# Optimization experiments

Measured on AMD Instinct MI355X. Metric: run time of the kernel, lower is better.

## Reference

```python
"""Two-layer bidirectional hybrid encoder trunk with post-norm DeepNorm residuals.

Each layer runs one combined input projection. Its output columns are partitioned between two
parallel head groups that read the same residual-stream input:
  group A: multi-head latent attention (low-rank q / kv compression with RMS-normed latents,
           decoupled rotary key shared by all heads), dense bidirectional, swept in 128-query blocks;
  group B: windowed grouped-query attention (|i - j| <= 128) with a learned per-head sink logit,
           full-head-dim rotary, computed on banded 128-blocks.
Each group output is RMS-normalised, the groups are concatenated and passed through one output
projection, then x <- LN(alpha * x + mixer(x)).
The channel mixer is a dense SwiGLU on even layers and a top-2-of-8 expert SwiGLU on odd layers,
then x <- LN(alpha * x + ffn(x)).

Input  x: (BATCH, SEQ, D_MODEL) float32.   Output: (BATCH, SEQ, D_MODEL).
"""
import jax
import jax.numpy as jnp
from jax import lax

D_MODEL = 2048
BATCH = 1
SEQ = 16384
DEPTH = 2

MLA_HEADS = D_MODEL // 256
MLA_NOPE_DIM = 128
MLA_ROPE_DIM = 64
MLA_V_DIM = 128
Q_LORA = D_MODEL // 4
KV_LORA = D_MODEL // 8
SWA_HEADS = D_MODEL // 256
SWA_KV_HEADS = SWA_HEADS // 4
SWA_HEAD_DIM = 128
WINDOW = 128
Q_BLOCK = 128
ROPE_THETA = 10000.0
MLA_OUT = MLA_HEADS * MLA_V_DIM
SWA_OUT = SWA_HEADS * SWA_HEAD_DIM
D_MIX = MLA_OUT + SWA_OUT
C_Q_END = Q_LORA
C_KV_END = C_Q_END + KV_LORA
K_PE_END = C_KV_END + MLA_ROPE_DIM
Q_S_END = K_PE_END + SWA_HEADS * SWA_HEAD_DIM
K_S_END = Q_S_END + SWA_KV_HEADS * SWA_HEAD_DIM
IN_COLS = K_S_END + SWA_KV_HEADS * SWA_HEAD_DIM
D_FF_DENSE = 5632
N_EXPERTS = 8
TOP_K = 2
D_FF_EXPERT = 7168
MOE_BLOCK = 512
N_DENSE = (DEPTH + 1) // 2
N_MOE = DEPTH // 2
ALPHA = (2 * DEPTH) ** 0.25
BETA = (8 * DEPTH) ** -0.25
LN_EPS = 1e-5
RMS_EPS = 1e-6
NEG_INF = -1e30


def layer_norm(x, g, b):
    xf = x.astype(jnp.float32)
    mu = jnp.mean(xf, axis=-1, keepdims=True)
    var = jnp.mean(jnp.square(xf - mu), axis=-1, keepdims=True)
    y = (xf - mu) * lax.rsqrt(var + LN_EPS) * g.astype(jnp.float32) + b.astype(jnp.float32)
    return y.astype(x.dtype)


def rms_norm(x, g):
    xf = x.astype(jnp.float32)
    y = xf * lax.rsqrt(jnp.mean(jnp.square(xf), axis=-1, keepdims=True) + RMS_EPS) * g.astype(jnp.float32)
    return y.astype(x.dtype)


def rope_tables(seq, dim):
    inv_freq = ROPE_THETA ** (-jnp.arange(0, dim, 2, dtype=jnp.float32) / dim)
    ang = jnp.arange(seq, dtype=jnp.float32)[:, None] * inv_freq[None, :]
    return jnp.cos(ang), jnp.sin(ang)


def apply_rope(t, cos, sin):
    tf = t.astype(jnp.float32)
    t1, t2 = jnp.split(tf, 2, axis=-1)
    c = cos[None, :, None, :]
    s = sin[None, :, None, :]
    return jnp.concatenate([t1 * c - t2 * s, t2 * c + t1 * s], axis=-1).astype(t.dtype)


def mla_attention(q_nope, q_pe, k_nope, k_pe, v):
    B, S, H, _ = q_nope.shape
    nb = S // Q_BLOCK
    scale = (MLA_NOPE_DIM + MLA_ROPE_DIM) ** -0.5
    qn = q_nope.reshape(B, nb, Q_BLOCK, H, MLA_NOPE_DIM).transpose(1, 0, 2, 3, 4)
    qp = q_pe.reshape(B, nb, Q_BLOCK, H, MLA_ROPE_DIM).transpose(1, 0, 2, 3, 4)

    def one_block(args):
        qn_b, qp_b = args
        s = (jnp.einsum('bqhd,bkhd->bhqk', qn_b, k_nope, preferred_element_type=jnp.float32)
             + jnp.einsum('bqhr,bkr->bhqk', qp_b, k_pe, preferred_element_type=jnp.float32)) * scale
        p = jax.nn.softmax(s, axis=-1).astype(v.dtype)
        return jnp.einsum('bhqk,bkhv->bqhv', p, v)

    o = lax.map(one_block, (qn, qp))
    return o.transpose(1, 0, 2, 3, 4).reshape(B, S, H, MLA_V_DIM)


def windowed_sink_gqa(q, k, v, sink):
    B, S, Hq, D = q.shape
    Hkv = k.shape[2]
    G = Hq // Hkv
    nb = S // Q_BLOCK
    qb = q.reshape(B, nb, Q_BLOCK, Hkv, G, D)
    pad = ((0, 0), (Q_BLOCK, Q_BLOCK), (0, 0), (0, 0))
    kp = jnp.pad(k, pad).reshape(B, nb + 2, Q_BLOCK, Hkv, D)
    vp = jnp.pad(v, pad).reshape(B, nb + 2, Q_BLOCK, Hkv, D)
    kb = jnp.concatenate([kp[:, :-2], kp[:, 1:-1], kp[:, 2:]], axis=2)
    vb = jnp.concatenate([vp[:, :-2], vp[:, 1:-1], vp[:, 2:]], axis=2)
    blk = jnp.arange(nb)[:, None] * Q_BLOCK
    qpos = blk + jnp.arange(Q_BLOCK)[None, :]
    kpos = blk - Q_BLOCK + jnp.arange(3 * Q_BLOCK)[None, :]
    mask = ((jnp.abs(qpos[:, :, None] - kpos[:, None, :]) <= WINDOW)
            & (kpos[:, None, :] >= 0) & (kpos[:, None, :] < S))
    s = jnp.einsum('bnqhgd,bnkhd->bnhgqk', qb, kb, preferred_element_type=jnp.float32) * (D ** -0.5)
    s = jnp.where(mask[None, :, None, None, :, :], s, NEG_INF)
    sink_f = sink.astype(jnp.float32).reshape(Hkv, G)[None, None, :, :, None, None]
    m = jnp.maximum(jnp.max(s, axis=-1, keepdims=True), sink_f)
    e = jnp.exp(s - m)
    p = (e / (jnp.sum(e, axis=-1, keepdims=True) + jnp.exp(sink_f - m))).astype(v.dtype)
    o = jnp.einsum('bnhgqk,bnkhd->bnqhgd', p, vb)
    return o.reshape(B, S, Hq, D)


def token_mixer(x, w_in, g_cq, w_qb, g_ckv, w_kvb, sink, g_out_mla, g_out_swa, w_out,
                cos_m, sin_m, cos_s, sin_s):
    B, S, _ = x.shape
    proj = x @ w_in
    c_q, c_kv, k_pe, q_s, k_s, v_s = jnp.split(
        proj, [C_Q_END, C_KV_END, K_PE_END, Q_S_END, K_S_END], axis=-1)
    q = (rms_norm(c_q, g_cq) @ w_qb).reshape(B, S, MLA_HEADS, MLA_NOPE_DIM + MLA_ROPE_DIM)
    q_nope = q[..., :MLA_NOPE_DIM]
    q_pe = apply_rope(q[..., MLA_NOPE_DIM:], cos_m, sin_m)
    kv = (rms_norm(c_kv, g_ckv) @ w_kvb).reshape(B, S, MLA_HEADS, MLA_NOPE_DIM + MLA_V_DIM)
    k_nope = kv[..., :MLA_NOPE_DIM]
    v_m = kv[..., MLA_NOPE_DIM:]
    k_pe = apply_rope(k_pe[:, :, None, :], cos_m, sin_m)[:, :, 0, :]
    o_mla = mla_attention(q_nope, q_pe, k_nope, k_pe, v_m).reshape(B, S, MLA_OUT)
    q_s = apply_rope(q_s.reshape(B, S, SWA_HEADS, SWA_HEAD_DIM), cos_s, sin_s)
    k_s = apply_rope(k_s.reshape(B, S, SWA_KV_HEADS, SWA_HEAD_DIM), cos_s, sin_s)
    v_s = v_s.reshape(B, S, SWA_KV_HEADS, SWA_HEAD_DIM)
    o_swa = windowed_sink_gqa(q_s, k_s, v_s, sink).reshape(B, S, SWA_OUT)
    merged = jnp.concatenate([rms_norm(o_mla, g_out_mla), rms_norm(o_swa, g_out_swa)], axis=-1)
    return merged @ w_out


def swiglu(x, wg, wu, wd):
    return (jax.nn.silu(x @ wg) * (x @ wu)) @ wd


def moe_swiglu(x, w_router, wg, wu, wd):
    B, S, D = x.shape
    N = B * S
    NK = N * TOP_K
    xf = x.reshape(N, D)
    logits = (xf @ w_router).astype(jnp.float32)
    top_l, top_e = lax.top_k(logits, TOP_K)
    gates = jax.nn.softmax(top_l, axis=-1).astype(x.dtype)
    flat_e = top_e.reshape(-1)
    flat_tok = jnp.repeat(jnp.arange(N, dtype=jnp.int32), TOP_K)
    flat_g = gates.reshape(-1)
    order = jnp.argsort(flat_e)
    se, stok, sg = flat_e[order], flat_tok[order], flat_g[order]
    counts = jnp.bincount(flat_e, length=N_EXPERTS)
    offs = jnp.cumsum(counts) - counts
    padded = (counts + MOE_BLOCK - 1) // MOE_BLOCK * MOE_BLOCK
    pad_end = jnp.cumsum(padded)
    pad_offs = pad_end - padded
    dest = pad_offs[se] + jnp.arange(NK, dtype=jnp.int32) - offs[se]
    cap = -(-NK // MOE_BLOCK) * MOE_BLOCK + N_EXPERTS * MOE_BLOCK
    n_blk = cap // MOE_BLOCK
    tok_buf = jnp.zeros((cap,), jnp.int32).at[dest].set(stok)
    gate_buf = jnp.zeros((cap,), x.dtype).at[dest].set(sg)
    blk_e = jnp.minimum(jnp.searchsorted(pad_end, jnp.arange(n_blk) * MOE_BLOCK, side='right'),
                        N_EXPERTS - 1).astype(jnp.int32)
    xs = xf[tok_buf].reshape(n_blk, MOE_BLOCK, D)

    def expert_block(args):
        xb, e = args
        return (jax.nn.silu(xb @ wg[e]) * (xb @ wu[e])) @ wd[e]

    ys = lax.map(expert_block, (xs, blk_e)).reshape(cap, D)
    out = jnp.zeros((N, D), x.dtype).at[tok_buf].add(ys * gate_buf[:, None])
    return out.reshape(B, S, D)


def setup_inputs(seed: int = 0) -> dict:
    key = jax.random.key(seed)
    ks = jax.random.split(key, 24)

    def nrm(k, shape, scale):
        return jax.random.normal(k, shape, jnp.float32) * scale

    def gain(k, shape):
        return 1.0 + 0.02 * jax.random.normal(k, shape, jnp.float32)

    x = jax.random.normal(ks[0], (BATCH, SEQ, D_MODEL), jnp.float32)
    v_cols = SWA_KV_HEADS * SWA_HEAD_DIM
    in_scale = jnp.concatenate([jnp.ones((IN_COLS - v_cols,), jnp.float32),
                                jnp.full((v_cols,), BETA, jnp.float32)])
    w_in = nrm(ks[1], (DEPTH, D_MODEL, IN_COLS), D_MODEL ** -0.5) * in_scale
    g_cq = gain(ks[2], (DEPTH, Q_LORA))
    w_qb = nrm(ks[3], (DEPTH, Q_LORA, MLA_HEADS * (MLA_NOPE_DIM + MLA_ROPE_DIM)), Q_LORA ** -0.5)
    g_ckv = gain(ks[4], (DEPTH, KV_LORA))
    kv_scale = jnp.tile(jnp.concatenate([jnp.ones((MLA_NOPE_DIM,), jnp.float32),
                                         jnp.full((MLA_V_DIM,), BETA, jnp.float32)]), MLA_HEADS)
    w_kvb = nrm(ks[5], (DEPTH, KV_LORA, MLA_HEADS * (MLA_NOPE_DIM + MLA_V_DIM)), KV_LORA ** -0.5) * kv_scale
    sink = nrm(ks[6], (DEPTH, SWA_HEADS), 0.5)
    g_out_mla = gain(ks[7], (DEPTH, MLA_OUT))
    g_out_swa = gain(ks[8], (DEPTH, SWA_OUT))
    w_out = nrm(ks[9], (DEPTH, D_MIX, D_MODEL), D_MIX ** -0.5 * BETA)
    ln1_g = gain(ks[10], (DEPTH, D_MODEL))
    ln1_b = nrm(ks[11], (DEPTH, D_MODEL), 0.02)
    dense_wg = nrm(ks[12], (N_DENSE, D_MODEL, D_FF_DENSE), D_MODEL ** -0.5 * BETA)
    dense_wu = nrm(ks[13], (N_DENSE, D_MODEL, D_FF_DENSE), D_MODEL ** -0.5 * BETA)
    dense_wd = nrm(ks[14], (N_DENSE, D_FF_DENSE, D_MODEL), D_FF_DENSE ** -0.5 * BETA)
    router_w = nrm(ks[15], (N_MOE, D_MODEL, N_EXPERTS), D_MODEL ** -0.5)
    moe_wg = nrm(ks[16], (N_MOE, N_EXPERTS, D_MODEL, D_FF_EXPERT), D_MODEL ** -0.5 * BETA)
    moe_wu = nrm(ks[17], (N_MOE, N_EXPERTS, D_MODEL, D_FF_EXPERT), D_MODEL ** -0.5 * BETA)
    moe_wd = nrm(ks[18], (N_MOE, N_EXPERTS, D_FF_EXPERT, D_MODEL), D_FF_EXPERT ** -0.5 * BETA)
    ln2_g = gain(ks[19], (DEPTH, D_MODEL))
    ln2_b = nrm(ks[20], (DEPTH, D_MODEL), 0.02)
    return {'x': x, 'w_in': w_in, 'g_cq': g_cq, 'w_qb': w_qb, 'g_ckv': g_ckv, 'w_kvb': w_kvb,
            'sink': sink, 'g_out_mla': g_out_mla, 'g_out_swa': g_out_swa, 'w_out': w_out,
            'ln1_g': ln1_g, 'ln1_b': ln1_b, 'dense_wg': dense_wg, 'dense_wu': dense_wu,
            'dense_wd': dense_wd, 'router_w': router_w, 'moe_wg': moe_wg, 'moe_wu': moe_wu,
            'moe_wd': moe_wd, 'ln2_g': ln2_g, 'ln2_b': ln2_b}


def reference(x, w_in, g_cq, w_qb, g_ckv, w_kvb, sink, g_out_mla, g_out_swa, w_out,
              ln1_g, ln1_b, dense_wg, dense_wu, dense_wd, router_w, moe_wg, moe_wu, moe_wd,
              ln2_g, ln2_b):
    S = x.shape[1]
    cos_m, sin_m = rope_tables(S, MLA_ROPE_DIM)
    cos_s, sin_s = rope_tables(S, SWA_HEAD_DIM)
    for l in range(DEPTH):
        mix = token_mixer(x, w_in[l], g_cq[l], w_qb[l], g_ckv[l], w_kvb[l], sink[l],
                          g_out_mla[l], g_out_swa[l], w_out[l], cos_m, sin_m, cos_s, sin_s)
        x = layer_norm(ALPHA * x + mix, ln1_g[l], ln1_b[l])
        j = l // 2
        if l % 2 == 0:
            ffn = swiglu(x, dense_wg[j], dense_wu[j], dense_wd[j])
        else:
            ffn = moe_swiglu(x, router_w[j], moe_wg[j], moe_wu[j], moe_wd[j])
        x = layer_norm(ALPHA * x + ffn, ln2_g[l], ln2_b[l])
    return x
```

## Files before the change

kernel.hip:

```cpp
#include <hip/hip_runtime.h>
#include <cstdio>
#include <cstdint>

#define LAS __attribute__((address_space(3)))
#define GAS __attribute__((address_space(1)))
typedef unsigned short bf16_t;
typedef short bf16x8 __attribute__((ext_vector_type(8)));
typedef short s16x4 __attribute__((ext_vector_type(4)));
typedef float f32x4 __attribute__((ext_vector_type(4)));
typedef float f32x16 __attribute__((ext_vector_type(16)));
typedef unsigned u32x4 __attribute__((ext_vector_type(4)));
typedef unsigned u32x2 __attribute__((ext_vector_type(2)));

constexpr int S = 16384, D = 2048, DEPTH = 2;
constexpr int IN_COLS = 2368, IN_PAD = 2560, QCOLS = 1536, KVCOLS = 2048, QLORA = 512, KVLORA = 256;
constexpr int FF = 5632, FFE = 7168, NE = 8;
constexpr int MOE_ROWS = 34816;
constexpr float ALPHA = 1.41421356237309515f, LN_EPS = 1e-5f, RMS_EPS = 1e-6f;
constexpr float SCALE_MLA = 0.07216878364870322f, SCALE_SWA = 0.08838834764831845f;

__device__ __forceinline__ unsigned cvt_pk_bf16(float lo, float hi) { unsigned r; asm volatile("v_cvt_pk_bf16_f32 %0, %1, %2" : "=v"(r) : "v"(lo), "v"(hi)); return r; }

__device__ __forceinline__ unsigned pk_fp8x4(float a, float b, float c, float d) { int w = 0; w = __builtin_amdgcn_cvt_pk_fp8_f32(a, b, w, false); w = __builtin_amdgcn_cvt_pk_fp8_f32(c, d, w, true); return (unsigned)w; }
typedef int v6i32 __attribute__((ext_vector_type(6)));
typedef unsigned u32x6 __attribute__((ext_vector_type(6)));
__device__ __forceinline__ u32x6 mx6_block(const f32x16 lo, const f32x16 hi, unsigned& sb) {
    float am = 0.f;
#pragma unroll
    for (int i = 0; i < 16; ++i) am = fmaxf(am, fmaxf(fabsf(lo[i]), fabsf(hi[i])));
    const unsigned bits = __float_as_uint(am);
    int e = (int)((bits >> 23) & 255u) - 126 - (((bits & 0x7fffffu) <= 0x700000u) ? 3 : 2);
    e = e < -120 ? -120 : e;
    const float scale = __uint_as_float((unsigned)(e + 127) << 23);
    sb = (unsigned)(e + 127) * 0x01010101u;
    u32x6 q;
    asm("v_cvt_scalef32_2xpk16_fp6_f32 %0, %1, %2, %3" : "=&v"(q) : "v"(lo), "v"(hi), "v"(scale));
    return q;
}
constexpr float X8_SCALE = 4.f, W8UP_SCALE = 64.f, W8DN_SCALE = 128.f, H8_SCALE = 16.f;
__device__ __forceinline__ int tid_opaque() { int t = threadIdx.x; asm volatile("" : "+v"(t)); return t; }

constexpr size_t MiB = 1u << 20;
constexpr size_t WS_CTL = 0, CTL_ZERO_BYTES = 1 * MiB;
constexpr size_t WS_COSM = 1 * MiB, WS_SINM = 3 * MiB, WS_COSS = 5 * MiB, WS_SINS = 9 * MiB;
constexpr size_t WS_PARTQ = 13 * MiB, WS_PARTKV = 14 * MiB, WS_PARTO = 15 * MiB;
constexpr size_t WS_SEL = 16 * MiB, WS_GATE = WS_SEL + 128 * 1024, WS_DEST = WS_GATE + 128 * 1024, WS_WGCNT = WS_DEST + 128 * 1024, WS_MOEMETA = WS_WGCNT + 32 * 1024, WS_ST1 = WS_MOEMETA + 4096, WS_ST2 = WS_ST1 + 128 * 1024;
constexpr size_t WS_W = 17 * MiB;
constexpr size_t SZ_WIN = (size_t)IN_PAD * D * 2, SZ_WQ = (size_t)QCOLS * QLORA * 2, SZ_WKV = (size_t)KVCOLS * KVLORA * 2, SZ_WOUT = (size_t)D * D * 2;
constexpr size_t WS_WIN = WS_W, WS_WQ = WS_WIN + 2 * SZ_WIN, WS_WKV = WS_WQ + 2 * SZ_WQ, WS_WOUT = WS_WKV + 2 * SZ_WKV;
constexpr size_t WS_WGU = WS_WOUT + 2 * SZ_WOUT, WS_WD = WS_WGU + (size_t)2 * FF * D, WS_WMGU = WS_WD + (size_t)D * FF;
constexpr size_t WS_WMD = WS_WMGU + (size_t)NE * 2 * FFE * D, WS_XA = WS_WMD + (size_t)NE * D * FFE;
constexpr size_t WS_XB = WS_XA + (size_t)S * D * 4, WS_X8 = WS_XB + (size_t)S * D * 2, WS_SCR = WS_X8 + (size_t)S * D;
constexpr size_t WS_CQ = WS_SCR, WS_CKV = WS_CQ + (size_t)S * 512 * 2, WS_KPE = WS_CKV + (size_t)S * 256 * 2, WS_QS = WS_KPE + (size_t)S * 64 * 2;
constexpr size_t WS_KS = WS_QS + (size_t)S * 1024 * 2, WS_VS = WS_KS + (size_t)S * 256 * 2, WS_Q = WS_VS + (size_t)S * 256 * 2, WS_KV = WS_Q + (size_t)S * QCOLS * 2;
constexpr size_t WS_OBUF = WS_KV + (size_t)S * KVCOLS * 2, WS_ATT_END = WS_OBUF + (size_t)S * D * 2;
constexpr size_t WS_XS = WS_SCR, WS_H = WS_XS + (size_t)MOE_ROWS * D * 2, WS_END0 = WS_H + (size_t)MOE_ROWS * FFE, WS_END = WS_END0 > WS_ATT_END ? WS_END0 : WS_ATT_END;
constexpr size_t WS_YP = (WS_END + 255) / 256 * 256, WS_END2 = WS_YP + (size_t)7 * 128 * 65536 * 2;
constexpr size_t WS_TAILMAP = WS_CTL + 512 * 1024;
static_assert(WS_H + (size_t)S * FF <= WS_END, "scratch union");
static_assert(WS_WIN % 256 == 0 && WS_XA % 256 == 0 && WS_H % 256 == 0 && WS_Q % 256 == 0, "alignment");
constexpr int CW_TMO = 0, CW_BAR = 4096;

#define XB_TMO      128
#define XB_XCNT(j)  (256  + 64 * (j))
#define XB_XSUB(j)  (1280 + 64 * (j))
#define XB_XGEN(j)  (2304 + 64 * (j))
#define XB_TOP      3328
#define XB_TOPGEN   3392
#define XCD_BAR_WORDS 3456
#define XB_SPIN_CAP (1u << 18)
__device__ __forceinline__ unsigned xb_ld(unsigned* p)              { return __hip_atomic_load(p, __ATOMIC_RELAXED, __HIP_MEMORY_SCOPE_AGENT); }
__device__ __forceinline__ unsigned xb_add(unsigned* p, unsigned v) { return __hip_atomic_fetch_add(p, v, __ATOMIC_RELAXED, __HIP_MEMORY_SCOPE_AGENT); }
__device__ __forceinline__ unsigned xb_xcc_id() { return (unsigned)__builtin_amdgcn_s_getreg((3 << 11) | 20) & 0xFu; }
#define XB_SPIN(cond, bar) do { unsigned _sp = 0; while (cond) { __builtin_amdgcn_s_sleep(1); \
    if ((++_sp & 255u) == 0u) { if (xb_ld(&(bar)[XB_TMO])) break; if (_sp > XB_SPIN_CAP) { atomicAdd(&(bar)[XB_TMO], 1u); break; } } } } while (0)
struct XcdBarrier { unsigned* bar; unsigned x; volatile LAS unsigned* st; };
__device__ __forceinline__ XcdBarrier xcd_barrier_post(unsigned* bar, volatile LAS unsigned* st) {
    XcdBarrier b; b.bar = bar; b.x = xb_xcc_id(); b.st = st;
    if (threadIdx.x == 0) (void)xb_add(&bar[XB_XCNT(b.x)], 1u);
    return b;
}
__device__ __forceinline__ void xcd_barrier_complete(unsigned* bar, unsigned x, unsigned& nloc, unsigned& nx) {
    const unsigned G = gridDim.x * gridDim.y * gridDim.z;
    unsigned sum, cnt, mine, sp = 0u;
    for (;;) {
        sum = 0u; cnt = 0u; mine = 0u;
#pragma unroll
        for (unsigned j = 0; j < 16; ++j) { const unsigned c = xb_ld(&bar[XB_XCNT(j)]); sum += c; cnt += (c > 0u) ? 1u : 0u; mine = (j == x) ? c : mine; }
        if (sum == G) break;
        __builtin_amdgcn_s_sleep(1);
        if ((++sp & 255u) == 0u) { if (xb_ld(&bar[XB_TMO])) break; if (sp > XB_SPIN_CAP) { atomicAdd(&bar[XB_TMO], 1u); break; } }
    }
    nloc = mine > 0u ? mine : 1u; nx = cnt > 0u ? cnt : 1u;
}
__device__ __forceinline__ void xcd_barrier(const XcdBarrier& b) {
    asm volatile("s_waitcnt vmcnt(0)" ::: "memory");
    __syncthreads();
    if (threadIdx.x == 0) {
        unsigned* bar = b.bar;
        __builtin_amdgcn_s_waitcnt(0);
        unsigned nloc = b.st[0], nx = b.st[1];
        if (nloc == 0u) { xcd_barrier_complete(bar, b.x, nloc, nx); b.st[0] = nloc; b.st[1] = nx; }
        const unsigned old = xb_add(&bar[XB_XSUB(b.x)], 1u);
        const unsigned gen = old / nloc;
        if (old + 1u == (gen + 1u) * nloc) {
            __builtin_amdgcn_fence(__ATOMIC_RELEASE, "agent");
            asm volatile("s_waitcnt vmcnt(0)" ::: "memory");
            const unsigned og = xb_add(&bar[XB_TOP], 1u);
            const unsigned tg = og / nx;
            if (og + 1u == (tg + 1u) * nx) xb_add(&bar[XB_TOPGEN], 1u);
            else XB_SPIN(xb_ld(&bar[XB_TOPGEN]) == tg, bar);
            __builtin_amdgcn_fence(__ATOMIC_ACQUIRE, "agent");
            xb_add(&bar[XB_XGEN(b.x)], 1u);
            asm volatile("s_waitcnt vmcnt(0)" ::: "memory");
        } else {
            XB_SPIN(xb_ld(&bar[XB_XGEN(b.x)]) == gen, bar);
            __builtin_amdgcn_fence(__ATOMIC_ACQUIRE, "agent");
            asm volatile("s_waitcnt vmcnt(0)" ::: "memory");
        }
    }
    __syncthreads();
}

namespace pg8 {
constexpr int BM = 256, BK = 64, HALF = 128, HTB = HALF * BK * 2, STAGE_BYTES = 8 * HTB, NXCD = 8, WGM = 8;
__host__ __device__ __forceinline__ int lds_byte(int r, int c) { const int st = (r >> 4) * 2 + (c >> 5), rr = r & 15, cc = c & 31, ob = rr * 64 + cc * 2; return st * 1024 + (ob ^ (((ob >> 9) & 1) << 5)); }
__host__ __device__ __forceinline__ void stage_rc(int b, int& R, int& C) { const int st = b / 1024, sb = b % 1024, swz = sb ^ (((sb >> 9) & 1) << 5); R = (st >> 1) * 16 + swz / 64; C = (st & 1) * 32 + (swz % 64) / 2; }
__host__ __device__ __forceinline__ int perm32(int rho) { const int n = rho >> 4, i = rho & 15; return 8 * (i >> 2) + 4 * n + (i & 3); }
struct Unit { int pm, pn, aux, kx; };
struct Gemm { const bf16_t* A; const bf16_t* Bt; int K; };
struct StaticOrder {
    static constexpr bool KSPLIT = false;
    int nM, nN, nwg, G, c;
    __device__ void init(int M, int N, int G_, int c_) { nM = M / BM; nN = N / BM; nwg = nM * nN; G = G_; c = c_; }
    __device__ bool next(int i, Unit& u) const {
        const long L = (long)i * G + c; if (L >= nwg) return false;
        int wgid = (int)L; { const int q = nwg / NXCD, r = nwg % NXCD, xcd = wgid % NXCD, off = wgid / NXCD; wgid = (xcd < r ? xcd * (q + 1) : r * (q + 1) + (xcd - r) * q) + off; }
        const int nig = WGM * nN, gid = wgid / nig, fm = gid * WGM, gsz = (nM - fm) < WGM ? (nM - fm) : WGM;
        u.pm = fm + ((wgid % nig) % gsz); u.pn = (wgid % nig) / gsz; u.aux = u.pn; return true;
    }
};
struct MoeOrder {
    static constexpr bool KSPLIT = false;
    int pb[9], NT, G, c, nwg;
    __device__ __forceinline__ bool next(int i, Unit& u) const { return at((long)i * G + c, u); }
    __device__ __forceinline__ bool at(long L, Unit& u) const {
        if (L >= nwg) return false;
        int wgid = (int)L; { const int q = nwg / NXCD, r = nwg % NXCD, xcd = wgid % NXCD, off = wgid / NXCD; wgid = (xcd < r ? xcd * (q + 1) : r * (q + 1) + (xcd - r) * q) + off; }
        int e = 0;
#pragma unroll
        for (int k = 1; k < 8; ++k) e += (wgid >= pb[k] * NT) ? 1 : 0;
        int pbe = pb[0], pbn = pb[1];
#pragma unroll
        for (int k = 1; k < 8; ++k) { if (e == k) { pbe = pb[k]; pbn = pb[k + 1]; } }
        const int l = wgid - pbe * NT, Pe = pbn - pbe;
        const int nig = WGM * NT, gid = l / nig, fm = gid * WGM, gsz = (Pe - fm) < WGM ? (Pe - fm) : WGM;
        u.pm = pbe + fm + ((l % nig) % gsz); const int pn = (l % nig) / gsz; u.pn = e * NT + pn; u.aux = pn; return true;
    }
};

struct TableOrder {
    static constexpr bool KSPLIT = false;
    const LAS int* tab; int n;
    __device__ __forceinline__ bool next(int i, Unit& u) const {
        if (i >= n) return false;
        u.pm = __builtin_amdgcn_readfirstlane(tab[4 * i]); u.pn = __builtin_amdgcn_readfirstlane(tab[4 * i + 1]); u.aux = __builtin_amdgcn_readfirstlane(tab[4 * i + 2]); return true;
    }
};
struct TableOrderK {
    static constexpr bool KSPLIT = true;
    const LAS int* tab; int n;
    __device__ __forceinline__ bool next(int i, Unit& u) const {
        if (i >= n) return false;
        u.pm = __builtin_amdgcn_readfirstlane(tab[4 * i]); u.pn = __builtin_amdgcn_readfirstlane(tab[4 * i + 1]); u.aux = __builtin_amdgcn_readfirstlane(tab[4 * i + 2]); u.kx = __builtin_amdgcn_readfirstlane(tab[4 * i + 3]); return true;
    }
};
typedef int v8i32 __attribute__((ext_vector_type(8)));
template <class Epi, class Sched, bool ALIGN_EPI, bool SP2, int FMT = 0>
__device__ __forceinline__ void gemm_phase(LAS unsigned char* lds, const Gemm g, const Sched& S, const Epi& E) {
    const int tid = tid_opaque(), wid = __builtin_amdgcn_readfirstlane(tid >> 6), lane = tid & 63, wr = wid >> 2, wc = wid & 3, fr = lane & 15, fq = lane >> 4;
    constexpr bool F8 = (FMT != 0);
    const int K = g.K, RB = F8 ? K : 2 * K, nt = RB / 128;
    unsigned voffA, voffB;
    { int R, C; stage_rc(tid * 16, R, C); const int Rb = Epi::PERM ? ((R & ~31) + perm32(R & 31)) : R; voffA = (unsigned)(R * RB + C * 2); voffB = (unsigned)(Rb * RB + C * 2); }
    const size_t rstep = (size_t)64 * RB;
    const size_t kstep = (size_t)(BK * 2);
    const size_t hstep = (size_t)HALF * RB;
    const size_t tstep = 2 * hstep;
    const unsigned ldsw = (unsigned)wid * 1024u;
    const int aoff = lds_byte(wr * 64 + fr, fq * 8), boff = lds_byte(wc * 32 + fr, fq * 8);
#define PG8_SA(b, h) (((b) * 2 + (h)) * HTB)
#define PG8_SB(b, h) ((4 + (b) * 2 + (h)) * HTB)
#define PG8_STAGE(bufoff, gbase, voff) do { _Pragma("unroll") for (int _i = 0; _i < 2; ++_i) \
        __builtin_amdgcn_global_load_lds((const unsigned*)((const char*)(gbase) + _i * rstep + (voff)), (LAS unsigned*)(lds + (bufoff) + ldsw + _i * 8192), 16, 0, 0); } while (0)
#define PG8_LDA(dst, b, h) do { _Pragma("unroll") for (int m = 0; m < 4; ++m) _Pragma("unroll") for (int k = 0; k < 2; ++k) dst[m][k] = *(const LAS bf16x8*)(lds + PG8_SA(b, h) + aoff + m * 2048 + k * 1024); } while (0)
#define PG8_LDB(dst, b, h) do { _Pragma("unroll") for (int n = 0; n < 2; ++n) _Pragma("unroll") for (int k = 0; k < 2; ++k) dst[n][k] = *(const LAS bf16x8*)(lds + PG8_SB(b, h) + boff + n * 2048 + k * 1024); } while (0)
#define PG8_CAT(x) __builtin_shufflevector(__builtin_bit_cast(u32x4, x[0]), __builtin_bit_cast(u32x4, x[1]), 0, 1, 2, 3, 4, 5, 6, 7)
#define PG8_D6(x) __builtin_bit_cast(v6i32, __builtin_shufflevector(__builtin_bit_cast(u32x4, x[0]), __builtin_bit_cast(u32x4, x[1]), 0, 1, 2, 3, 4, 5))
#define PG8_S6(x) ((int)__builtin_bit_cast(u32x4, x[1])[2])
#define PG8_MMA(ai, bj, At, Bt) do { __builtin_amdgcn_s_setprio(1); if constexpr (FMT == 1) { _Pragma("unroll") for (int m = 0; m < 4; ++m) _Pragma("unroll") for (int n = 0; n < 2; ++n) \
        asm volatile("v_mfma_f32_16x16x128_f8f6f4 %0, %1, %2, %0" : "+v"(acc[ai][bj][m][n]) : "v"(__builtin_bit_cast(v8i32, PG8_CAT(Bt[n]))), "v"(__builtin_bit_cast(v8i32, PG8_CAT(At[m])))); } \
        else if constexpr (FMT == 2) { _Pragma("unroll") for (int m = 0; m < 4; ++m) _Pragma("unroll") for (int n = 0; n < 2; ++n) \
        acc[ai][bj][m][n] = __builtin_amdgcn_mfma_scale_f32_16x16x128_f8f6f4(__builtin_bit_cast(v8i32, PG8_CAT(Bt[n])), __builtin_bit_cast(v8i32, PG8_CAT(At[m])), acc[ai][bj][m][n], 2, 2, 0, PG8_S6(Bt[n]), 0, PG8_S6(At[m])); } \
        else { _Pragma("unroll") for (int m = 0; m < 4; ++m) _Pragma("unroll") for (int n = 0; n < 2; ++n) _Pragma("unroll") for (int k = 0; k < 2; ++k) \
        acc[ai][bj][m][n] = __builtin_amdgcn_mfma_f32_16x16x32_bf16(Bt[n][k], At[m][k], acc[ai][bj][m][n], 0, 0, 0); } __builtin_amdgcn_s_setprio(0); } while (0)
#define PG8_WAIT_V(n) asm volatile("s_waitcnt vmcnt(" #n ")" ::: "memory")
#define PG8_WAIT_L(n) asm volatile("s_waitcnt lgkmcnt(" #n ")" ::: "memory")
#define PG8_BAR __builtin_amdgcn_s_barrier()
#define PG8_SCHED __builtin_amdgcn_sched_barrier(0)
    Unit cur, nxt; int ui = 0;
    if (!S.next(0, cur)) return;
    constexpr bool KS = Sched::KSPLIT;
    auto k_off = [&](const Unit& u) -> size_t { if constexpr (KS) { if (u.kx) return (size_t)((u.kx >> 8) & 255) * (size_t)(nt / (u.kx >> 16)) * 128; } return 0; };
    auto k_cnt = [&](const Unit& u) -> int { if constexpr (KS) { if (u.kx) return nt / (u.kx >> 16); } return nt; };
    int ntc = k_cnt(cur);
    f32x4 acc[2][2][4][2];
#pragma unroll
    for (int a = 0; a < 2; ++a)
#pragma unroll
        for (int b = 0; b < 2; ++b)
#pragma unroll
            for (int m = 0; m < 4; ++m)
#pragma unroll
                for (int n = 0; n < 2; ++n) acc[a][b][m][n] = (f32x4){0.f, 0.f, 0.f, 0.f};
    bf16x8 At[4][2], B0[2][2], B1[2][2];
    const char* cA = (const char*)g.A + (size_t)cur.pm * tstep + k_off(cur); const char* cB = (const char*)g.Bt + (size_t)cur.pn * tstep + k_off(cur);
    if constexpr (SP2) {
        PG8_STAGE(PG8_SB(0, 0), cB, voffB); PG8_STAGE(PG8_SB(0, 1), cB + hstep, voffB); PG8_STAGE(PG8_SA(0, 0), cA, voffA); PG8_STAGE(PG8_SA(0, 1), cA + hstep, voffA);
        if (wr == 1) PG8_BAR;
        PG8_WAIT_V(2); PG8_BAR;
        PG8_STAGE(PG8_SB(1, 0), cB + kstep, voffB); PG8_STAGE(PG8_SA(1, 0), cA + kstep, voffA); PG8_STAGE(PG8_SB(1, 1), cB + hstep + kstep, voffB);
        PG8_WAIT_V(6); PG8_BAR;
    } else {
        PG8_STAGE(PG8_SB(0, 0), cB, voffB); PG8_STAGE(PG8_SA(0, 0), cA, voffA); PG8_STAGE(PG8_SB(0, 1), cB + hstep, voffB); PG8_STAGE(PG8_SA(0, 1), cA + hstep, voffA);
        if (wr == 1) PG8_BAR;
        PG8_WAIT_V(4); PG8_BAR;
        PG8_STAGE(PG8_SB(1, 0), cB + kstep, voffB); PG8_STAGE(PG8_SA(1, 0), cA + kstep, voffA); PG8_STAGE(PG8_SB(1, 1), cB + hstep + kstep, voffB);
        PG8_WAIT_V(6); PG8_BAR;
    }
    for (;;) {
        const bool has_next = S.next(ui + 1, nxt);
        const char* nA = has_next ? (const char*)g.A + (size_t)nxt.pm * tstep + k_off(nxt) : cA; const char* nB = has_next ? (const char*)g.Bt + (size_t)nxt.pn * tstep + k_off(nxt) : cB;
        for (int t = 0; t < ntc; t += 2) {
            if constexpr (Epi::MID_T >= 0) { if (t == Epi::MID_T) { const int l2 = tid_opaque() & 63; E.mid(acc, cur, wr, wc, l2 & 15, l2 >> 4); } }
            const bool last = (t == ntc - 2);
            const char* a1 = cA + (size_t)(t + 1) * kstep;
            const char* a2 = last ? nA : cA + (size_t)(t + 2) * kstep; const char* b2 = last ? nB : cB + (size_t)(t + 2) * kstep;
            const char* a3 = a2 + kstep; const char* b3 = b2 + kstep;
            if constexpr (SP2) {
            PG8_LDB(B0, 0, 0); PG8_LDB(B1, 0, 1); PG8_SCHED; PG8_LDA(At, 0, 0); PG8_STAGE(PG8_SA(1, 1), a1 + hstep, voffA);
            PG8_WAIT_V(8); PG8_WAIT_L(0); PG8_BAR; PG8_MMA(0, 0, At, B0); PG8_MMA(0, 1, At, B1); PG8_BAR; PG8_SCHED;
            PG8_LDA(At, 0, 1); PG8_STAGE(PG8_SB(0, 0), b2, voffB); PG8_STAGE(PG8_SB(0, 1), b2 + hstep, voffB); PG8_STAGE(PG8_SA(0, 0), a2, voffA);
            PG8_WAIT_V(8); PG8_WAIT_L(0); PG8_BAR; PG8_MMA(1, 0, At, B0); PG8_MMA(1, 1, At, B1); PG8_BAR; PG8_SCHED;
            PG8_LDB(B0, 1, 0); PG8_LDB(B1, 1, 1); PG8_SCHED; PG8_LDA(At, 1, 0); PG8_STAGE(PG8_SA(0, 1), a2 + hstep, voffA);
            PG8_WAIT_V(8); PG8_WAIT_L(0); PG8_BAR; PG8_MMA(0, 0, At, B0); PG8_MMA(0, 1, At, B1); PG8_BAR; PG8_SCHED;
            PG8_LDA(At, 1, 1); PG8_STAGE(PG8_SB(1, 0), b3, voffB); PG8_STAGE(PG8_SB(1, 1), b3 + hstep, voffB); PG8_STAGE(PG8_SA(1, 0), a3, voffA);
            PG8_WAIT_V(8); PG8_WAIT_L(0); PG8_BAR; PG8_MMA(1, 0, At, B0); PG8_MMA(1, 1, At, B1); PG8_BAR; PG8_SCHED;
            } else {
            PG8_LDB(B0, 0, 0); PG8_SCHED; PG8_LDA(At, 0, 0); PG8_STAGE(PG8_SA(1, 1), a1 + hstep, voffA);
            PG8_WAIT_L(8); PG8_BAR; PG8_WAIT_L(0); PG8_MMA(0, 0, At, B0); PG8_BAR; PG8_SCHED;
            PG8_LDB(B1, 0, 1); PG8_STAGE(PG8_SB(0, 0), b2, voffB);
            PG8_BAR; PG8_WAIT_L(0); PG8_MMA(0, 1, At, B1); PG8_BAR;
            PG8_LDA(At, 0, 1); PG8_STAGE(PG8_SA(0, 0), a2, voffA);
            PG8_BAR; PG8_WAIT_L(0); PG8_MMA(1, 0, At, B0); PG8_BAR; PG8_SCHED;
            PG8_STAGE(PG8_SB(0, 1), b2 + hstep, voffB);
            PG8_WAIT_V(6); PG8_BAR; PG8_MMA(1, 1, At, B1); PG8_BAR;
            PG8_LDB(B0, 1, 0); PG8_SCHED; PG8_LDA(At, 1, 0); PG8_STAGE(PG8_SA(0, 1), a2 + hstep, voffA);
            PG8_WAIT_L(8); PG8_BAR; PG8_WAIT_L(0); PG8_MMA(0, 0, At, B0); PG8_BAR; PG8_SCHED;
            PG8_LDB(B1, 1, 1); PG8_STAGE(PG8_SB(1, 0), b3, voffB);
            PG8_BAR; PG8_WAIT_L(0); PG8_MMA(0, 1, At, B1); PG8_BAR;
            PG8_LDA(At, 1, 1); PG8_STAGE(PG8_SA(1, 0), a3, voffA);
            PG8_BAR; PG8_WAIT_L(0); PG8_MMA(1, 0, At, B0); PG8_BAR; PG8_SCHED;
            PG8_STAGE(PG8_SB(1, 1), b3 + hstep, voffB);
            PG8_WAIT_V(6); PG8_BAR; PG8_MMA(1, 1, At, B1); PG8_BAR;
            }
        }
        if constexpr (ALIGN_EPI) { if (wr == 0) PG8_BAR; }
        if constexpr (F8) asm volatile("s_nop 15\n\ts_nop 15" ::: "memory");
        { const int l2 = tid_opaque() & 63; E(acc, cur, wr, wc, l2 & 15, l2 >> 4); }
        if (!has_next) break;
#pragma unroll
        for (int a = 0; a < 2; ++a)
#pragma unroll
            for (int b = 0; b < 2; ++b)
#pragma unroll
                for (int m = 0; m < 4; ++m)
#pragma unroll
                    for (int n = 0; n < 2; ++n) acc[a][b][m][n] = (f32x4){0.f, 0.f, 0.f, 0.f};
        cur = nxt; cA = nA; cB = nB; ++ui; ntc = k_cnt(cur);
        if constexpr (ALIGN_EPI) { if (wr == 1) PG8_BAR; }
    }
    PG8_WAIT_V(0);
    if constexpr (!ALIGN_EPI) { if (wr == 0) PG8_BAR; }
    PG8_BAR;
#undef PG8_SA
#undef PG8_SB
#undef PG8_STAGE
#undef PG8_LDA
#undef PG8_LDB
#undef PG8_MMA
#undef PG8_CAT
#undef PG8_D6
#undef PG8_S6
#undef PG8_WAIT_V
#undef PG8_WAIT_L
#undef PG8_BAR
#undef PG8_SCHED
}

__device__ __forceinline__ u32x4 pack8(const f32x4 a, const f32x4 b) { u32x4 w; w.x = cvt_pk_bf16(a[0], a[1]); w.y = cvt_pk_bf16(a[2], a[3]); w.z = cvt_pk_bf16(b[0], b[1]); w.w = cvt_pk_bf16(b[2], b[3]); return w; }
__device__ __forceinline__ u32x2 pack4(const f32x4 a) { u32x2 w; w.x = cvt_pk_bf16(a[0], a[1]); w.y = cvt_pk_bf16(a[2], a[3]); return w; }

constexpr int RM_BITS = 4;
template <int B = RM_BITS>
__device__ __forceinline__ f32x4 rmant(const f32x4 v) {
    f32x4 r;
#pragma unroll
    for (int i = 0; i < 4; ++i) r[i] = __uint_as_float((__float_as_uint(v[i]) + (1u << (22 - B))) & ~((1u << (23 - B)) - 1u));
    return r;
}
constexpr int RM_BITS_V = 3;
struct EpiInProj {
    static constexpr int MID_T = -1;
    static constexpr bool PERM = true;
    bf16_t *cq, *ckv, *kpe, *qs, *ks, *vs; float *partq, *partkv; const float *cosm, *sinm, *coss, *sins;
    __device__ __forceinline__ void operator()(const f32x4 (&acc)[2][2][4][2], const Unit& u, int wr, int wc, int fr, int fq) const {
        const int row0 = u.pm * BM + wr * 64 + fr;
#pragma unroll
        for (int bj = 0; bj < 2; ++bj) {
            const int tc0 = u.aux * BM + bj * HALF + wc * 32 + fq * 8;
            if (tc0 < 768) {
                bf16_t* base; float* part; int ld, col, ps;
                if (tc0 < 512) { base = cq; ld = 512; col = tc0; part = partq; ps = 16; } else { base = ckv; ld = 256; col = tc0 - 512; part = partkv; ps = 8; }
#pragma unroll
                for (int ai = 0; ai < 2; ++ai)
#pragma unroll
                    for (int m = 0; m < 4; ++m) { const int row = row0 + ai * HALF + m * 16; const f32x4 v0 = acc[ai][bj][m][0], v1 = acc[ai][bj][m][1];
                        *(u32x4*)(base + (size_t)row * ld + col) = pack8(v0, v1);
                        float ss = (v0[0] * v0[0] + v0[1] * v0[1]) + (v0[2] * v0[2] + v0[3] * v0[3]) + (v1[0] * v1[0] + v1[1] * v1[1]) + (v1[2] * v1[2] + v1[3] * v1[3]);
                        ss += __shfl_xor(ss, 16); ss += __shfl_xor(ss, 32);
                        if (fq == 0) part[(size_t)row * ps + (col >> 5)] = ss; }
            } else if (tc0 < 2112) {
                bf16_t* base; const float *ct, *st; int ld, col, half, tw, g;
                if (tc0 < 832) { g = (tc0 - 768) >> 3; base = kpe; ld = 64; col = 4 * g; half = 32; ct = cosm; st = sinm; tw = 32; }
                else if (tc0 < 1856) { const int j = tc0 - 832; g = (j & 127) >> 3; base = qs; ld = 1024; col = (j >> 7) * 128 + 4 * g; half = 64; ct = coss; st = sins; tw = 64; }
                else { const int j = tc0 - 1856; g = (j & 127) >> 3; base = ks; ld = 256; col = (j >> 7) * 128 + 4 * g; half = 64; ct = coss; st = sins; tw = 64; }
#pragma unroll
                for (int ai = 0; ai < 2; ++ai)
#pragma unroll
                    for (int m = 0; m < 4; ++m) { const int row = row0 + ai * HALF + m * 16; const f32x4 x1 = acc[ai][bj][m][0], x2 = acc[ai][bj][m][1];
                        const f32x4 c = *(const f32x4*)(ct + (size_t)row * tw + 4 * g), s = *(const f32x4*)(st + (size_t)row * tw + 4 * g);
                        const f32x4 o1 = x1 * c - x2 * s, o2 = x2 * c + x1 * s;
                        if (tc0 < 832) { unsigned char* kp = (unsigned char*)kpe + (size_t)row * 64 + col;
                            *(unsigned*)kp = pk_fp8x4(o1[0], o1[1], o1[2], o1[3]); *(unsigned*)(kp + 32) = pk_fp8x4(o2[0], o2[1], o2[2], o2[3]); }
                        else { *(u32x2*)(base + (size_t)row * ld + col) = pack4(o1); *(u32x2*)(base + (size_t)row * ld + col + half) = pack4(o2); } }
            } else if (tc0 < 2368) {
                const int col = tc0 - 2112;
#pragma unroll
                for (int ai = 0; ai < 2; ++ai)
#pragma unroll
                    for (int m = 0; m < 4; ++m) { const int row = row0 + ai * HALF + m * 16; *(u32x4*)(vs + (size_t)row * 256 + col) = pack8(acc[ai][bj][m][0], acc[ai][bj][m][1]); }
            }
        }
    }
};
struct EpiQ {
    static constexpr int MID_T = -1;
    static constexpr bool PERM = true;
    bf16_t* q; const float *partq, *cosm, *sinm;
    __device__ __forceinline__ void operator()(const f32x4 (&acc)[2][2][4][2], const Unit& u, int wr, int wc, int fr, int fq) const {
        const int row0 = u.pm * BM + wr * 64 + fr;
        float rs[2][4];
#pragma unroll
        for (int ai = 0; ai < 2; ++ai)
#pragma unroll
            for (int m = 0; m < 4; ++m) { const f32x4* p = (const f32x4*)(partq + (size_t)(row0 + ai * HALF + m * 16) * 16); const f32x4 s = (p[0] + p[1]) + (p[2] + p[3]);
                rs[ai][m] = 1.0f / sqrtf(((s[0] + s[1]) + (s[2] + s[3])) * (1.0f / 512.0f) + RMS_EPS); }
#pragma unroll
        for (int bj = 0; bj < 2; ++bj) {
            const int tc0 = u.aux * BM + bj * HALF + wc * 32 + fq * 8, head = tc0 / 192, j = tc0 - head * 192;
            if (j < 128) {
#pragma unroll
                for (int ai = 0; ai < 2; ++ai)
#pragma unroll
                    for (int m = 0; m < 4; ++m) { const int row = row0 + ai * HALF + m * 16; *(u32x4*)(q + (size_t)row * QCOLS + tc0) = pack8(rmant(acc[ai][bj][m][0] * rs[ai][m]), rmant(acc[ai][bj][m][1] * rs[ai][m])); }
            } else {
                const int g = (j - 128) >> 3, col = head * 192 + 128 + 4 * g;
#pragma unroll
                for (int ai = 0; ai < 2; ++ai)
#pragma unroll
                    for (int m = 0; m < 4; ++m) { const int row = row0 + ai * HALF + m * 16; const f32x4 x1 = acc[ai][bj][m][0] * rs[ai][m], x2 = acc[ai][bj][m][1] * rs[ai][m];
                        const f32x4 c = *(const f32x4*)(cosm + (size_t)row * 32 + 4 * g), s = *(const f32x4*)(sinm + (size_t)row * 32 + 4 * g);
                        const f32x4 r1 = x1 * c - x2 * s, r2 = x2 * c + x1 * s; unsigned char* q8 = (unsigned char*)(q + (size_t)row * QCOLS + head * 192 + 128) + 4 * g;
                        *(unsigned*)q8 = pk_fp8x4(r1[0], r1[1], r1[2], r1[3]); *(unsigned*)(q8 + 32) = pk_fp8x4(r2[0], r2[1], r2[2], r2[3]); }
            }
        }
    }
};
struct EpiKV {
    static constexpr int MID_T = -1;
    static constexpr bool PERM = true;
    bf16_t* kv; const float* partkv;
    __device__ __forceinline__ void operator()(const f32x4 (&acc)[2][2][4][2], const Unit& u, int wr, int wc, int fr, int fq) const {
        const int row0 = u.pm * BM + wr * 64 + fr;
#pragma unroll
        for (int ai = 0; ai < 2; ++ai)
#pragma unroll
            for (int m = 0; m < 4; ++m) { const int row = row0 + ai * HALF + m * 16; const f32x4* p = (const f32x4*)(partkv + (size_t)row * 8); const f32x4 s = p[0] + p[1];
                const float rs = 1.0f / sqrtf(((s[0] + s[1]) + (s[2] + s[3])) * (1.0f / 256.0f) + RMS_EPS);
#pragma unroll
                for (int bj = 0; bj < 2; ++bj) { const int col = u.aux * BM + bj * HALF + wc * 32 + fq * 8; f32x4 k0 = acc[ai][bj][m][0] * rs, k1 = acc[ai][bj][m][1] * rs; if (bj == 0) { k0 = rmant(k0); k1 = rmant(k1); } else { k0 = rmant<RM_BITS_V>(k0); k1 = rmant<RM_BITS_V>(k1); } *(u32x4*)(kv + (size_t)row * KVCOLS + col) = pack8(k0, k1); } }
    }
};
struct EpiResid {
    static constexpr int MID_T = -1;
    static constexpr bool PERM = true;
    const float* xin; float* y; float sc;
    __device__ __forceinline__ void operator()(const f32x4 (&acc)[2][2][4][2], const Unit& u, int wr, int wc, int fr, int fq) const {
        const int row0 = u.pm * BM + wr * 64 + fr;
#pragma unroll
        for (int ai = 0; ai < 2; ++ai)
#pragma unroll
            for (int m = 0; m < 4; ++m) { const size_t ro = (size_t)(row0 + ai * HALF + m * 16) * D;
#pragma unroll
                for (int bj = 0; bj < 2; ++bj) { const size_t o = ro + u.aux * BM + bj * HALF + wc * 32 + fq * 8;
                    const f32x4 a0 = *(const f32x4*)(xin + o), a1 = *(const f32x4*)(xin + o + 4);
                    *(f32x4*)(y + o) = a0 * ALPHA + acc[ai][bj][m][0] * sc; *(f32x4*)(y + o + 4) = a1 * ALPHA + acc[ai][bj][m][1] * sc; }
                asm volatile("" ::: "memory"); }
    }
};
struct EpiResidLN {
    static constexpr int MID_T = -1;
    static constexpr bool PERM = true, PROBE2 = false;
    const float* yin; float* y; float sc; const float* st; const float* g; const float* b;
    __device__ __forceinline__ void operator()(const f32x4 (&acc)[2][2][4][2], const Unit& u, int wr, int wc, int fr, int fq) const {
        const int row0 = u.pm * BM + wr * 64 + fr, col0 = u.aux * BM + wc * 32 + fq * 8;
        f32x4 gg[2][2], bb[2][2];
#pragma unroll
        for (int bj = 0; bj < 2; ++bj)
#pragma unroll
            for (int n = 0; n < 2; ++n) { gg[bj][n] = *(const f32x4*)(g + col0 + bj * HALF + 4 * n); bb[bj][n] = *(const f32x4*)(b + col0 + bj * HALF + 4 * n); }
#pragma unroll
        for (int ai = 0; ai < 2; ++ai)
#pragma unroll
            for (int m = 0; m < 4; ++m) { const int row = row0 + ai * HALF + m * 16; const size_t ro = (size_t)row * D; const float mu = st[2 * row], rs = st[2 * row + 1];
#pragma unroll
                for (int bj = 0; bj < 2; ++bj) { const size_t o = ro + col0 + bj * HALF;
                    const f32x4 a0 = *(const f32x4*)(yin + o), a1 = *(const f32x4*)(yin + o + 4);
                    const f32x4 x0 = (a0 - mu) * rs * gg[bj][0] + bb[bj][0], x1 = (a1 - mu) * rs * gg[bj][1] + bb[bj][1];
                    *(f32x4*)(y + o) = x0 * ALPHA + acc[ai][bj][m][0] * sc; *(f32x4*)(y + o + 4) = x1 * ALPHA + acc[ai][bj][m][1] * sc; }
                asm volatile("" ::: "memory"); }
    }
};
template <bool LNIN> struct EpiOutProj {
    static constexpr bool PERM = true, PROBE2 = false; static constexpr int MID_T = 16;
    const float* xin; float* y; const float* parto; const float* st; const float* g; const float* b;
    __device__ __forceinline__ void sums(int row, float& a, float& c) const { const f32x4* p = (const f32x4*)(parto + (size_t)row * 16); const f32x4 u = p[0] + p[1], v = p[2] + p[3];
        a = ((u[0] + u[1]) + (u[2] + u[3])) * (1.0f / 1024.0f) + RMS_EPS; c = ((v[0] + v[1]) + (v[2] + v[3])) * (1.0f / 1024.0f) + RMS_EPS; }
    __device__ __forceinline__ void mid(f32x4 (&acc)[2][2][4][2], const Unit& u, int wr, int wc, int fr, int fq) const {
        const int row0 = u.pm * BM + wr * 64 + fr;
#pragma unroll
        for (int ai = 0; ai < 2; ++ai)
#pragma unroll
            for (int m = 0; m < 4; ++m) { float a, c; sums(row0 + ai * HALF + m * 16, a, c); const float r = sqrtf(c / a);
#pragma unroll
                for (int bj = 0; bj < 2; ++bj) { acc[ai][bj][m][0] *= r; acc[ai][bj][m][1] *= r; } }
    }
    __device__ __forceinline__ void operator()(const f32x4 (&acc)[2][2][4][2], const Unit& u, int wr, int wc, int fr, int fq) const {
        const int row0 = u.pm * BM + wr * 64 + fr, col0 = u.aux * BM + wc * 32 + fq * 8;
        f32x4 gg[2][2], bb[2][2];
        if (LNIN) {
#pragma unroll
            for (int bj = 0; bj < 2; ++bj)
#pragma unroll
                for (int n = 0; n < 2; ++n) { gg[bj][n] = *(const f32x4*)(g + col0 + bj * HALF + 4 * n); bb[bj][n] = *(const f32x4*)(b + col0 + bj * HALF + 4 * n); }
        }
#pragma unroll
        for (int ai = 0; ai < 2; ++ai)
#pragma unroll
            for (int m = 0; m < 4; ++m) { const int row = row0 + ai * HALF + m * 16; const size_t ro = (size_t)row * D; float a, c; sums(row, a, c); const float rsw = 1.0f / sqrtf(c);
                float mu = 0.f, rs = 1.f; if (LNIN) { mu = st[2 * row]; rs = st[2 * row + 1]; }
#pragma unroll
                for (int bj = 0; bj < 2; ++bj) { const size_t o = ro + col0 + bj * HALF;
                    f32x4 x0 = *(const f32x4*)(xin + o), x1 = *(const f32x4*)(xin + o + 4);
                    if (LNIN) { x0 = (x0 - mu) * rs * gg[bj][0] + bb[bj][0]; x1 = (x1 - mu) * rs * gg[bj][1] + bb[bj][1]; }
                    *(f32x4*)(y + o) = x0 * ALPHA + acc[ai][bj][m][0] * rsw; *(f32x4*)(y + o + 4) = x1 * ALPHA + acc[ai][bj][m][1] * rsw; }
                asm volatile("" ::: "memory"); }
    }
};
struct EpiSwiglu8 {
    static constexpr int MID_T = -1;
    static constexpr bool PERM = true;
    unsigned char* h; int ldh; float sc;
    __device__ __forceinline__ void operator()(const f32x4 (&acc)[2][2][4][2], const Unit& u, int wr, int wc, int fr, int fq) const {
        const int row0 = u.pm * BM + wr * 64 + fr, col = u.aux * HALF + wc * 32 + fq * 8;
#pragma unroll
        for (int ai = 0; ai < 2; ++ai)
#pragma unroll
            for (int m = 0; m < 4; ++m) { f32x4 r0, r1;
#pragma unroll
                for (int k = 0; k < 4; ++k) { const float g0 = acc[ai][0][m][0][k] * sc, g1 = acc[ai][0][m][1][k] * sc;
                    r0[k] = __builtin_amdgcn_fmed3f(g0 * __builtin_amdgcn_rcpf(1.0f + __builtin_amdgcn_exp2f(-1.4426950408889634f * g0)) * (acc[ai][1][m][0][k] * (sc * H8_SCALE)), -448.f, 448.f);
                    r1[k] = __builtin_amdgcn_fmed3f(g1 * __builtin_amdgcn_rcpf(1.0f + __builtin_amdgcn_exp2f(-1.4426950408889634f * g1)) * (acc[ai][1][m][1][k] * (sc * H8_SCALE)), -448.f, 448.f); }
                u32x2 w; w.x = pk_fp8x4(r0[0], r0[1], r0[2], r0[3]); w.y = pk_fp8x4(r1[0], r1[1], r1[2], r1[3]);
                *(u32x2*)(h + (size_t)(row0 + ai * HALF + m * 16) * ldh + col) = w; }
    }
};
struct EpiSwiglu6 {
    static constexpr bool PERM = true, PROBE2 = false; static constexpr int MID_T = -1;
    unsigned char* h; int ldh;
    __device__ __forceinline__ void operator()(const f32x4 (&acc)[2][2][4][2], const Unit& u, int wr, int wc, int fr, int fq) const {
#pragma unroll
        for (int ai = 0; ai < 2; ++ai) {
            float v[4][8];
#pragma unroll
            for (int m = 0; m < 4; ++m)
#pragma unroll
                for (int c = 0; c < 8; ++c) { const float g = acc[ai][0][m][c >> 2][c & 3], uu = acc[ai][1][m][c >> 2][c & 3];
                    v[m][c] = g * __builtin_amdgcn_rcpf(1.0f + __builtin_amdgcn_exp2f(-1.4426950408889634f * g)) * uu; }
            float s1[2][2][8];
#pragma unroll
            for (int mm = 0; mm < 2; ++mm)
#pragma unroll
                for (int c = 0; c < 8; ++c) { auto r = __builtin_amdgcn_permlane32_swap(__float_as_uint(v[mm][c]), __float_as_uint(v[mm + 2][c]), false, false);
                    s1[mm][0][c] = __uint_as_float(r[0]); s1[mm][1][c] = __uint_as_float(r[1]); }
            f32x16 lo, hi;
#pragma unroll
            for (int hh = 0; hh < 2; ++hh)
#pragma unroll
                for (int c = 0; c < 8; ++c) { auto r = __builtin_amdgcn_permlane16_swap(__float_as_uint(s1[0][hh][c]), __float_as_uint(s1[1][hh][c]), false, false);
                    if (hh == 0) { lo[c] = __uint_as_float(r[0]); lo[8 + c] = __uint_as_float(r[1]); } else { hi[c] = __uint_as_float(r[0]); hi[8 + c] = __uint_as_float(r[1]); } }
            unsigned sb; const u32x6 q = mx6_block(lo, hi, sb);
            unsigned char* o = h + (size_t)(u.pm * BM + ai * HALF + wr * 64 + fq * 16 + fr) * ldh + u.aux * 128 + 16 * wc;
            *(u32x4*)o = (u32x4){q[0], q[1], q[2], q[3]}; *(u32x4*)(o + 64) = (u32x4){q[4], q[5], sb, 0u};
        }
    }
};
struct EpiBf16Out {
    static constexpr int MID_T = -1;
    static constexpr bool PERM = true;
    bf16_t* o; int ld; float sc;
    __device__ __forceinline__ void operator()(const f32x4 (&acc)[2][2][4][2], const Unit& u, int wr, int wc, int fr, int fq) const {
        const int row0 = u.pm * BM + wr * 64 + fr;
#pragma unroll
        for (int ai = 0; ai < 2; ++ai)
#pragma unroll
            for (int m = 0; m < 4; ++m)
#pragma unroll
                for (int bj = 0; bj < 2; ++bj) *(u32x4*)(o + (size_t)(row0 + ai * HALF + m * 16) * ld + u.aux * BM + bj * HALF + wc * 32 + fq * 8) = pack8(acc[ai][bj][m][0] * sc, acc[ai][bj][m][1] * sc);
    }
};
struct EpiBf16OutK {
    static constexpr int MID_T = -1;
    static constexpr bool PERM = true;
    bf16_t* o; bf16_t* yp;
    __device__ __forceinline__ void operator()(const f32x4 (&acc)[2][2][4][2], const Unit& u, int wr, int wc, int fr, int fq) const {
        bf16_t* base; int ld;
        if (u.kx) { base = yp + ((size_t)(((u.kx >> 8) & 255) * 128 + (u.kx & 255) - 1) * 256 + wr * 64 + fr) * 256; ld = 256; }
        else { base = o + (size_t)(u.pm * BM + wr * 64 + fr) * D + u.aux * BM; ld = D; }
#pragma unroll
        for (int ai = 0; ai < 2; ++ai)
#pragma unroll
            for (int m = 0; m < 4; ++m)
#pragma unroll
                for (int bj = 0; bj < 2; ++bj) *(u32x4*)(base + (size_t)(ai * HALF + m * 16) * ld + bj * HALF + wc * 32 + fq * 8) = pack8(acc[ai][bj][m][0], acc[ai][bj][m][1]);
    }
};
}

namespace att {
constexpr int NW = 8, QBLK = 32, KVBLK = 64;
constexpr float THR = 8.f;
constexpr int PPITCH = 80;
constexpr int SHM_V = KVBLK * 128 * 2, SHM_K = KVBLK * 272, SHM_P = KVBLK * PPITCH;
constexpr int OFF_V = 0, OFF_K = 3 * SHM_V, OFF_P = OFF_K + 2 * SHM_K,     OFF_WS = OFF_P + 2 * SHM_P, OFF_QP = OFF_WS + NW * 64 * 4, SHM_ATTN = OFF_QP + NW * 4096;
typedef LAS const char* lptr;
typedef short v4i16_t __attribute__((ext_vector_type(4)));
#define SBAR() __builtin_amdgcn_sched_barrier(0)
#define PIN(x) asm volatile("" : "+v"(x))
__device__ __forceinline__ int crow(int r, int hi) { return (r & 3) + 8 * (r >> 2) + 4 * hi; }
__device__ __forceinline__ bf16x8 ldk(lptr p) { return *(const LAS bf16x8*)p; }
__device__ __forceinline__ s16x4 vtr(lptr p) { return __builtin_bit_cast(s16x4, __builtin_amdgcn_ds_read_tr16_b64_v4i16((LAS v4i16_t*)p)); }
__device__ __forceinline__ int v_st(int k, int c) { const int kk = (k & ~0xC) | ((k & 4) << 1) | ((k & 8) >> 1); return ((kk >> 3) * 4 + (c >> 5)) * 512 + ((kk & 7) * 32 + (c & 31)) * 2; }
__device__ __forceinline__ int v_rd_base(int lane) { return ((lane & 3) << 3) | (((lane >> 2) & 3) << 6) | (((lane >> 4) & 1) << 5) | (((lane >> 5) & 1) << 8); }
__device__ __forceinline__ bf16x8 pk4(float a0, float a1, float a2, float a3, float a4, float a5, float a6, float a7) {
  const unsigned x0 = cvt_pk_bf16(a0, a1), x1 = cvt_pk_bf16(a2, a3), y0 = cvt_pk_bf16(a4, a5), y1 = cvt_pk_bf16(a6, a7);
  auto r0 = __builtin_amdgcn_permlane32_swap(x0, y0, false, false); auto r1 = __builtin_amdgcn_permlane32_swap(x1, y1, false, false);
  u32x4 w = {r0[0], r1[0], r0[1], r1[1]}; return __builtin_bit_cast(bf16x8, w);
}
constexpr int PD = 3;
__device__ __forceinline__ bf16x8 kfrag(lptr kb, int n) { const int d0 = n >> 1, h = n & 1; return ldk(kb + h * (32 * 272) + d0 * 32); }
typedef int v8i32_t __attribute__((ext_vector_type(8)));
__device__ __forceinline__ v8i32_t cat8(const bf16x8 a, const bf16x8 b) { return __builtin_bit_cast(v8i32_t, __builtin_shufflevector(__builtin_bit_cast(u32x4, a), __builtin_bit_cast(u32x4, b), 0, 1, 2, 3, 4, 5, 6, 7)); }
template <int NQ, bool DO_QK, bool DO_FIN>
__device__ __forceinline__ void phaseA(f32x16& C0, f32x16& C1, const f32x16& P0, const f32x16& P1, float alphaP, float& l_reg, bf16x8 (&pa)[4],
                                       lptr kb, lptr pb, const bf16x8 (&rq)[2], const bf16x8 (&qr)[8]) {
  constexpr bool R8 = NQ > 8;
  constexpr int NN = 16, NF = NN + (R8 ? 2 : 0);
  float s0 = 0.f, s1 = 0.f, s2 = 0.f, s3 = 0.f;
  bf16x8 f[NN + PD]; bf16x8 ra[2][2];
  if (DO_QK) {
#pragma unroll
    for (int n = 0; n < PD; ++n) f[n] = kfrag(kb, n);
  }
#pragma unroll
  for (int n = 0; n < NF; ++n) {
    if (DO_QK) {
      if (n < NN) {
        if (n + PD < NN) f[n + PD] = kfrag(kb, n + PD);
        if (R8) { if (n == 11) { ra[0][0] = ldk(pb); ra[0][1] = ldk(pb + 16); } if (n == 13) { ra[1][0] = ldk(pb + 32 * PPITCH); ra[1][1] = ldk(pb + 32 * PPITCH + 16); } }
        const bf16x8 qf = qr[n >> 1];
        if (n == 0)            C0 = __builtin_amdgcn_mfma_f32_32x32x16_bf16(f[n], qf, f32x16{}, 0, 0, 0);
        else if (n == 1)       C1 = __builtin_amdgcn_mfma_f32_32x32x16_bf16(f[n], qf, f32x16{}, 0, 0, 0);
        else if ((n & 1) == 0) C0 = __builtin_amdgcn_mfma_f32_32x32x16_bf16(f[n], qf, C0, 0, 0, 0);
        else                   C1 = __builtin_amdgcn_mfma_f32_32x32x16_bf16(f[n], qf, C1, 0, 0, 0);
      } else if (R8) {
        const int h = n - NN;
        if (h == 0) C0 = __builtin_amdgcn_mfma_scale_f32_32x32x64_f8f6f4(cat8(ra[0][0], ra[0][1]), cat8(rq[0], rq[1]), C0, 0, 0, 0, 0x7F7F7F7F, 0, 0x7F7F7F7F);
        else        C1 = __builtin_amdgcn_mfma_scale_f32_32x32x64_f8f6f4(cat8(ra[1][0], ra[1][1]), cat8(rq[0], rq[1]), C1, 0, 0, 0, 0x7F7F7F7F, 0, 0x7F7F7F7F);
      }
    }
    if (DO_FIN) {
#pragma unroll
      for (int e = n * 32 / NF; e < (n + 1) * 32 / NF; ++e) { const float v = e < 16 ? P0[e & 15] : P1[e & 15]; if ((e & 3) == 0) s0 += v; else if ((e & 3) == 1) s1 += v; else if ((e & 3) == 2) s2 += v; else s3 += v; }
      PIN(s0); PIN(s1); PIN(s2); PIN(s3);
      if (n == NF / 8)     { pa[0] = pk4(P0[0], P0[1], P0[2], P0[3], P0[4], P0[5], P0[6], P0[7]); PIN(pa[0]); }
      if (n == 3 * NF / 8) { pa[1] = pk4(P0[8], P0[9], P0[10], P0[11], P0[12], P0[13], P0[14], P0[15]); PIN(pa[1]); }
      if (n == 5 * NF / 8) { pa[2] = pk4(P1[0], P1[1], P1[2], P1[3], P1[4], P1[5], P1[6], P1[7]); PIN(pa[2]); }
      if (n == 7 * NF / 8) { pa[3] = pk4(P1[8], P1[9], P1[10], P1[11], P1[12], P1[13], P1[14], P1[15]); PIN(pa[3]); }
    }
    SBAR();
  }
  if (DO_FIN) { float ps = (s0 + s1) + (s2 + s3); auto rr = __builtin_amdgcn_permlane32_swap(__float_as_uint(ps), __float_as_uint(ps), false, false);
    ps = __uint_as_float(rr[0]) + __uint_as_float(rr[1]); l_reg = l_reg * alphaP + ps; }
}
template <bool MASK, bool DO_PV, bool DO_SM>
__device__ __forceinline__ void phaseB(f32x16 (&o)[4], const bf16x8 (&pa)[4], f32x16& C0, f32x16& C1, float& m_reg, float& alpha, lptr vb, float Cs, float thr_raw, int qi, int k0, int hi) {
  s16x4 vl[16 + PD], vh[16 + PD];
  if (DO_PV) {
#pragma unroll
    for (int n = 0; n < PD; ++n) { const int d0 = n & 3, ks = n >> 2; vl[n] = vtr(vb + d0 * 512 + ks * 4096); vh[n] = vtr(vb + d0 * 512 + ks * 4096 + 2048); }
  }
  float mx = -3.0e38f, mnC = 0.f;
#pragma unroll
  for (int n = 0; n < 16; ++n) {
    if (DO_PV) {
      const int d0 = n & 3, ks = n >> 2;
      if (n + PD < 16) { const int d1 = (n + PD) & 3, k1 = (n + PD) >> 2; vl[n + PD] = vtr(vb + d1 * 512 + k1 * 4096); vh[n + PD] = vtr(vb + d1 * 512 + k1 * 4096 + 2048); }
      const bf16x8 vf = (bf16x8){vl[n][0], vl[n][1], vl[n][2], vl[n][3], vh[n][0], vh[n][1], vh[n][2], vh[n][3]};
      o[d0] = __builtin_amdgcn_mfma_f32_32x32x16_bf16(pa[ks], vf, o[d0], 0, 0, 0);
    }
    if (DO_SM) {
      if (n < 4) {
#pragma unroll
        for (int e = n * 8; e < n * 8 + 8; ++e) {
          if (MASK) { const int d = qi - (k0 + (e < 16 ? 0 : 32) + crow(e & 15, hi)); if (d > 128 || d < -128) { if (e < 16) C0[e & 15] = -1e30f; else C1[e & 15] = -1e30f; } }
          mx = fmaxf(mx, e < 16 ? C0[e & 15] : C1[e & 15]); }
        PIN(mx);
      } else if (n == 4) {
        auto rr = __builtin_amdgcn_permlane32_swap(__float_as_uint(mx), __float_as_uint(mx), false, false);
        const float pmax = fmaxf(__uint_as_float(rr[0]), __uint_as_float(rr[1]));
        const bool keep = __all(pmax - m_reg <= thr_raw);
        const float mn = keep ? m_reg : fmaxf(m_reg, pmax);
        alpha = __builtin_amdgcn_exp2f((m_reg - mn) * Cs); m_reg = mn; mnC = -mn * Cs; PIN(alpha); PIN(mnC);
      } else {
#pragma unroll
        for (int e = (n - 5) * 32 / 11; e < (n - 4) * 32 / 11; ++e) {
          if (e < 16) C0[e] = __builtin_amdgcn_exp2f(fmaf(C0[e], Cs, mnC)); else C1[e - 16] = __builtin_amdgcn_exp2f(fmaf(C1[e - 16], Cs, mnC)); }
        if ((n - 5) * 32 / 11 < 16) PIN(C0); if ((n - 4) * 32 / 11 > 16) PIN(C1);
      }
    }
    SBAR();
  }
}

template <int DQK, bool MASK, int LDQ, int LDK, int LDP, int LDV, int LDO>
__device__ __forceinline__ void attn_body(const bf16_t* __restrict__ Qb, const bf16_t* __restrict__ Kb, const bf16_t* __restrict__ Pb, const bf16_t* __restrict__ Vb,
                                          bf16_t* __restrict__ Ob, float* __restrict__ ssq, int q0, int kstart, int NT, float scale, float sink_raw, LAS char* lds) {
  constexpr int NQ = DQK / 16;
  const float Cs = scale * 1.4426950408889634f, thr_raw = THR / scale;
  const int tid = tid_opaque(), wid = tid >> 6, lane = tid & 63, r32 = lane & 31, hi = lane >> 5;
  LAS char* V_lds = lds + OFF_V; LAS char* K_lds = lds + OFF_K; LAS char* P_lds = lds + OFF_P;
  LAS float* ws = (LAS float*)(lds + OFF_WS) + wid * 64; LAS float* li_l = ws; LAS float* al_l = ws + 32;
  float m_reg = MASK ? sink_raw : -1e30f, l_reg = MASK ? 1.f : 0.f; f32x16 o[4] = {}; bf16x8 qr[8];
  const bf16_t* Qw = Qb + (long)(wid * QBLK + r32) * LDQ + hi * 8;
  LAS char* Qp = lds + OFF_QP + wid * 4096 + lane * 16;
#pragma unroll
  for (int d0 = 0; d0 < 8; ++d0) qr[d0] = *reinterpret_cast<const bf16x8*>(Qw + d0 * 16);
  bf16x8 rq[2] = {};
  if (NQ > 8) {
    const unsigned char* q8 = (const unsigned char*)(Qb + (long)(wid * QBLK + r32) * LDQ + 128) + hi * 32;
    rq[0] = *reinterpret_cast<const bf16x8*>(q8); rq[1] = *reinterpret_cast<const bf16x8*>(q8 + 16);
  }
  const int sr = tid >> 4, sc = (tid & 15) * 8, vst0 = v_st(sr, sc), vst1 = v_st(32 + sr, sc);
  const int pr = tid >> 3, pc = (tid & 7) * 8;
  const lptr kb0 = (lptr)K_lds + r32 * 272 + hi * 16, pb0 = (lptr)P_lds + r32 * PPITCH + hi * 32, vb0 = (lptr)V_lds + v_rd_base(lane);
  const int qi = q0 + wid * QBLK + r32;
  bf16x8 vs0, vs1, ks0, ks1; u32x2 ps0;
  const unsigned voff0 = sr * LDV + sc, voff1 = (32 + sr) * LDV + sc, koff0 = sr * LDK + sc, koff1 = (32 + sr) * LDK + sc, poff = pr * LDP + pc;
#define SLOAD(k0) do { const bf16_t* Vt = Vb + (long)(k0) * LDV; const bf16_t* Kt = Kb + (long)(k0) * LDK; \
    vs0 = *reinterpret_cast<const bf16x8*>(Vt + voff0); vs1 = *reinterpret_cast<const bf16x8*>(Vt + voff1); \
    ks0 = *reinterpret_cast<const bf16x8*>(Kt + koff0); ks1 = *reinterpret_cast<const bf16x8*>(Kt + koff1); \
    if (NQ > 8) { const unsigned char* Pt = (const unsigned char*)Pb + (long)(k0) * LDP; ps0 = *reinterpret_cast<const u32x2*>(Pt + poff); } } while (0)
#define SWRITE(kb_, vo_) do { *(LAS bf16x8*)(V_lds + (vo_) + vst0) = vs0; *(LAS bf16x8*)(V_lds + (vo_) + vst1) = vs1; \
    *(LAS bf16x8*)(K_lds + (kb_) * SHM_K + sr * 272 + sc * 2) = ks0; *(LAS bf16x8*)(K_lds + (kb_) * SHM_K + (32 + sr) * 272 + sc * 2) = ks1; \
    if (NQ > 8) *(LAS u32x2*)(P_lds + (kb_) * SHM_P + pr * PPITCH + pc) = ps0; } while (0)
#define SWAIT() asm volatile("s_waitcnt vmcnt(0)" ::: "memory")
#define RESC(a) do { if (__any((a) < 1.f)) { if (hi == 0) al_l[r32] = (a); asm volatile("s_waitcnt lgkmcnt(0)" ::: "memory"); \
    _Pragma("unroll") for (int d = 0; d < 4; ++d) _Pragma("unroll") for (int r = 0; r < 16; ++r) o[d][r] *= al_l[crow(r, hi)]; } } while (0)
#define ROTV() do { const int t_ = vprev; vprev = vcur; vcur = vnext; vnext = t_; } while (0)
  f32x16 pA0, pA1, pB0, pB1; float alA = 1.f, alB = 1.f; bf16x8 pa[4];
  int vprev = 0, vcur = SHM_V, vnext = 2 * SHM_V;
  SLOAD(kstart); SWAIT(); SWRITE(0, 0); __syncthreads();
  SLOAD(kstart + KVBLK);
  phaseA<NQ, true, false>(pA0, pA1, pA0, pA1, 1.f, l_reg, pa, kb0, pb0, rq, qr);
  SWAIT(); SWRITE(1, SHM_V);
  phaseB<MASK, false, true>(o, pa, pA0, pA1, m_reg, alA, vb0, Cs, thr_raw, qi, kstart, hi);
  __syncthreads();
  for (int j = 1; j + 1 < NT; j += 2) {
    SBAR(); SLOAD(kstart + (j + 1) * KVBLK); SBAR();
    phaseA<NQ, true, true>(pB0, pB1, pA0, pA1, alA, l_reg, pa, kb0 + SHM_K, pb0 + SHM_P, rq, qr);
    SWAIT(); SWRITE(0, vnext);
    phaseB<MASK, true, true>(o, pa, pB0, pB1, m_reg, alB, vb0 + vprev, Cs, thr_raw, qi, kstart + j * KVBLK, hi);
    RESC(alB); ROTV(); __syncthreads();
    SBAR(); if (j + 2 < NT) SLOAD(kstart + (j + 2) * KVBLK); SBAR();
    phaseA<NQ, true, true>(pA0, pA1, pB0, pB1, alB, l_reg, pa, kb0, pb0, rq, qr);
    if (j + 2 < NT) { SWAIT(); SWRITE(1, vnext); }
    phaseB<MASK, true, true>(o, pa, pA0, pA1, m_reg, alA, vb0 + vprev, Cs, thr_raw, qi, kstart + (j + 1) * KVBLK, hi);
    RESC(alA); ROTV(); __syncthreads();
  }
  SBAR(); phaseA<NQ, true, true>(pB0, pB1, pA0, pA1, alA, l_reg, pa, kb0 + SHM_K, pb0 + SHM_P, rq, qr);
  phaseB<MASK, true, true>(o, pa, pB0, pB1, m_reg, alB, vb0 + vprev, Cs, thr_raw, qi, kstart + (NT - 1) * KVBLK, hi);
  RESC(alB); ROTV();
  phaseA<NQ, false, true>(pA0, pA1, pB0, pB1, alB, l_reg, pa, kb0, pb0, rq, qr);
  phaseB<MASK, true, false>(o, pa, pA0, pA1, m_reg, alA, vb0 + vprev, Cs, thr_raw, qi, 0, hi);
  if (hi == 0) li_l[r32] = l_reg; asm volatile("s_waitcnt lgkmcnt(0)" ::: "memory");
  bf16_t* Ow = Ob + (long)(wid * QBLK) * LDO;
#pragma unroll
  for (int r = 0; r < 16; ++r) { const int orow = crow(r, hi); const float rl = __builtin_amdgcn_rcpf(li_l[orow]); float sq = 0.f;
#pragma unroll
    for (int d0 = 0; d0 < 4; ++d0) { const float v = o[d0][r] * rl; sq += v * v; Ow[(long)orow * LDO + d0 * 32 + r32] = (bf16_t)(cvt_pk_bf16(v, v) & 0xffffu); }
#pragma unroll
    for (int s = 1; s < 32; s <<= 1) sq += __shfl_xor(sq, s);
    if (r32 == 0) ssq[(long)(wid * QBLK + orow) * 16] = sq; }
  __syncthreads();
#undef SLOAD
#undef SWRITE
#undef SWAIT
#undef RESC
#undef ROTV
}
#undef SBAR
#undef PIN
}

constexpr int NWAVES = 8;
#ifndef PROBE_ATT
#define PROBE_ATT 1
#endif
#ifndef PROBE_PRO
#define PROBE_PRO 1
#endif
#ifndef PROBE_MOEUP
#define PROBE_MOEUP 1
#endif
constexpr int RING_BYTES = 133120;
constexpr int MISC_OFF = 139264, LDS_BYTES = 147456;
static_assert(att::SHM_ATTN <= MISC_OFF && RING_BYTES <= MISC_OFF, "LDS map");
constexpr int NPHASE = 21;

__device__ const float INVF[64] = {
 1.000000000e+00f, 8.659643531e-01f, 7.498942018e-01f, 6.493816376e-01f, 5.623413324e-01f, 4.869675338e-01f, 4.216965139e-01f, 3.651741147e-01f, 3.162277639e-01f, 2.738419771e-01f, 2.371373773e-01f, 2.053525001e-01f, 1.778279394e-01f, 1.539926529e-01f, 1.333521456e-01f, 1.154781953e-01f,
 1.000000015e-01f, 8.659642935e-02f, 7.498942316e-02f, 6.493816525e-02f, 5.623413250e-02f, 4.869675264e-02f, 4.216964915e-02f, 3.651741147e-02f, 3.162277490e-02f, 2.738419548e-02f, 2.371373773e-02f, 2.053525113e-02f, 1.778279431e-02f, 1.539926510e-02f, 1.333521400e-02f, 1.154781971e-02f,
 9.999999776e-03f, 8.659643121e-03f, 7.498942316e-03f, 6.493816152e-03f, 5.623413250e-03f, 4.869675264e-03f, 4.216964822e-03f, 3.651741194e-03f, 3.162277630e-03f, 2.738419687e-03f, 2.371373819e-03f, 2.053525066e-03f, 1.778279431e-03f, 1.539926510e-03f, 1.333521446e-03f, 1.154782018e-03f,
 1.000000047e-03f, 8.659643354e-04f, 7.498941850e-04f, 6.493816036e-04f, 5.623413017e-04f, 4.869675322e-04f, 4.216965172e-04f, 3.651741135e-04f, 3.162277571e-04f, 2.738419571e-04f, 2.371373703e-04f, 2.053525095e-04f, 1.778279402e-04f, 1.539926598e-04f, 1.333521504e-04f, 1.154782003e-04f };

struct Args { const float* in[21]; float* out; unsigned char* ws; int ph_lo, ph_hi; };

__device__ __forceinline__ float wave_sum(float v) {
#pragma unroll
    for (int o = 1; o < 64; o <<= 1) v += __shfl_xor(v, o);
    return v;
}
__device__ __forceinline__ void sincos_acc(float ang, float& sn, float& cs) {
    const double a = (double)ang;
    const double n = __builtin_rint(a * 0.63661977236758134308);
    double r = __builtin_fma(-n, 1.57079632679489655800, a); r = __builtin_fma(-n, 6.12323399573676603587e-17, r);
    const double r2 = r * r;
    double sp = 1.0 / 6227020800.0; sp = __builtin_fma(sp, r2, -1.0 / 39916800.0); sp = __builtin_fma(sp, r2, 1.0 / 362880.0); sp = __builtin_fma(sp, r2, -1.0 / 5040.0);
    sp = __builtin_fma(sp, r2, 1.0 / 120.0); sp = __builtin_fma(sp, r2, -1.0 / 6.0); sp = __builtin_fma(sp * r2, r, r);
    double cp = 1.0 / 479001600.0; cp = __builtin_fma(cp, r2, -1.0 / 3628800.0); cp = __builtin_fma(cp, r2, 1.0 / 40320.0); cp = __builtin_fma(cp, r2, -1.0 / 720.0);
    cp = __builtin_fma(cp, r2, 1.0 / 24.0); cp = __builtin_fma(cp, r2, -0.5); cp = __builtin_fma(cp, r2, 1.0);
    const int q = ((int)n) & 3;
    const double s_ = (q & 1) ? cp : sp, c_ = (q & 1) ? sp : cp;
    sn = (float)((q & 2) ? -s_ : s_); cs = (float)(((q + 1) & 2) ? -c_ : c_);
}

__device__ __forceinline__ int src_quad(int kind, int n, int coff) {
    if (kind == 0) return coff + n;
    if (kind == 1) {
        if (n < 768 || (n >= 2112 && n < 2368)) return n;
        if (n >= 2368) return -1;
        int base, half, j;
        if (n < 832) { base = 768; half = 32; j = n - 768; } else if (n < 1856) { j = (n - 832) & 127; base = n - j; half = 64; } else { j = (n - 1856) & 127; base = n - j; half = 64; }
        const int g = j >> 3, e = j & 7; return base + (e < 4 ? 4 * g : half + 4 * g);
    }
    { const int head = n / 192, j = n - head * 192; if (j < 128) return n; const int jj = j - 128, g = jj >> 3, e = jj & 7; return head * 192 + 128 + (e < 4 ? 4 * g : 32 + 4 * g); }
}
__device__ __forceinline__ void tr_item(const float* __restrict__ src, int Nsrc, int K, bf16_t* __restrict__ dst, int k0, int n0, int kind, int coff,
                                        const float* __restrict__ gain, const float* __restrict__ gain2, LAS unsigned* scr, int lane) {
    const int nl = 4 * (lane & 15), ks = lane >> 4;
    const int sq = src_quad(kind, n0 + nl, coff);
#pragma unroll 4
    for (int r = 0; r < 16; ++r) {
        const int k = k0 + 8 * r + 2 * ks;
        f32x4 a = (f32x4){0.f, 0.f, 0.f, 0.f}, b = a;
        if (sq >= 0) { a = *(const f32x4*)(src + (size_t)k * Nsrc + sq); b = *(const f32x4*)(src + (size_t)(k + 1) * Nsrc + sq); }
        if (gain) { const float ga = (gain2 && k >= 1024) ? gain2[k - 1024] : gain[k], gb = (gain2 && k + 1 >= 1024) ? gain2[k + 1 - 1024] : gain[k + 1]; a *= ga; b *= gb; }
#pragma unroll
        for (int j = 0; j < 4; ++j) scr[(nl + j) * 65 + 4 * r + ks] = cvt_pk_bf16(a[j], b[j]);
    }
    asm volatile("s_waitcnt lgkmcnt(0)" ::: "memory");
#pragma unroll 4
    for (int it = 0; it < 16; ++it) {
        const int row = it * 4 + (lane >> 4), ch = lane & 15;
        const LAS unsigned* p = scr + row * 65 + 4 * ch;
        u32x4 w; w.x = p[0]; w.y = p[1]; w.z = p[2]; w.w = p[3];
        *(u32x4*)(dst + (size_t)(n0 + row) * K + k0 + 8 * ch) = w;
    }
    asm volatile("s_waitcnt lgkmcnt(0)" ::: "memory");
}
__device__ __forceinline__ void tr_item8(const float* __restrict__ src, int Nsrc, int K, unsigned char* __restrict__ dst, int k0, int n0, int scol, float scale, LAS unsigned* scr, int lane) {
    const int nl = 4 * (lane & 15), ks = lane >> 4;
#pragma unroll 4
    for (int r = 0; r < 16; ++r) {
        const int k = k0 + 16 * r + 4 * ks; const float* p = src + (size_t)k * Nsrc + scol + nl;
        const f32x4 a = *(const f32x4*)p * scale, b = *(const f32x4*)(p + Nsrc) * scale, c = *(const f32x4*)(p + 2 * (size_t)Nsrc) * scale, d = *(const f32x4*)(p + 3 * (size_t)Nsrc) * scale;
#pragma unroll
        for (int j = 0; j < 4; ++j) scr[(nl + j) * 65 + 4 * r + ks] = pk_fp8x4(a[j], b[j], c[j], d[j]);
    }
    asm volatile("s_waitcnt lgkmcnt(0)" ::: "memory");
#pragma unroll 4
    for (int it = 0; it < 16; ++it) {
        const int row = it * 4 + (lane >> 4), ch = lane & 15;
        const LAS unsigned* p = scr + row * 65 + 4 * ch;
        u32x4 w; w.x = p[0]; w.y = p[1]; w.z = p[2]; w.w = p[3];
        *(u32x4*)(dst + (size_t)(n0 + row) * K + k0 + 16 * ch) = w;
    }
    asm volatile("s_waitcnt lgkmcnt(0)" ::: "memory");
}
__device__ __forceinline__ void tr_item6(const float* __restrict__ src, int Nsrc, unsigned char* __restrict__ dst, int t, int n0, int scol, LAS unsigned* scr, int lane) {
    const int nl = 4 * (lane & 15), ks = lane >> 4;
    f32x4 a[16], b[16];
#pragma unroll
    for (int r = 0; r < 16; ++r) {
        const int kk = 8 * r + 2 * ks, k = 16 * t + 256 * (kk >> 4) + (kk & 15); const float* p = src + (size_t)k * Nsrc + scol + nl;
        a[r] = __builtin_nontemporal_load((const f32x4*)p); b[r] = __builtin_nontemporal_load((const f32x4*)(p + Nsrc));
    }
#pragma unroll
    for (int r = 0; r < 16; ++r) {
#pragma unroll
        for (int j = 0; j < 4; ++j) scr[(nl + j) * 65 + 4 * r + ks] = cvt_pk_bf16(a[r][j], b[r][j]);
    }
    asm volatile("s_waitcnt lgkmcnt(0)" ::: "memory");
#pragma unroll 1
    for (int it = 0; it < 4; ++it) {
        const int pidx = it * 64 + lane, n = pidx >> 2, g = pidx & 3;
        const LAS unsigned* p = scr + n * 65 + 2 * g;
        f32x16 lo, hi;
#pragma unroll
        for (int j = 0; j < 8; ++j) { const unsigned d0 = p[8 * j], d1 = p[8 * j + 1];
            const float x0 = __uint_as_float(d0 << 16), x1 = __uint_as_float(d0 & 0xffff0000u), x2 = __uint_as_float(d1 << 16), x3 = __uint_as_float(d1 & 0xffff0000u);
            if (j < 4) { lo[4 * j] = x0; lo[4 * j + 1] = x1; lo[4 * j + 2] = x2; lo[4 * j + 3] = x3; } else { hi[4 * (j - 4)] = x0; hi[4 * (j - 4) + 1] = x1; hi[4 * (j - 4) + 2] = x2; hi[4 * (j - 4) + 3] = x3; } }
        unsigned sb; const u32x6 q = mx6_block(lo, hi, sb);
        unsigned char* o = dst + (size_t)(n0 + n) * 2048 + t * 128 + 16 * g;
        *(u32x4*)o = (u32x4){q[0], q[1], q[2], q[3]}; *(u32x4*)(o + 64) = (u32x4){q[4], q[5], sb, 0u};
    }
    asm volatile("s_waitcnt lgkmcnt(0)" ::: "memory");
}
__device__ __forceinline__ void tr_item6c(const float* __restrict__ src, int Nsrc, int K, unsigned char* __restrict__ dst, int t, int n0, LAS unsigned* scr, int lane) {
    const int nl = 4 * (lane & 15), ks = lane >> 4;
    f32x4 a[16], b[16];
#pragma unroll
    for (int r = 0; r < 16; ++r) {
        const int k = 128 * t + 8 * r + 2 * ks; const float* p = src + (size_t)k * Nsrc + n0 + nl;
        a[r] = __builtin_nontemporal_load((const f32x4*)p); b[r] = __builtin_nontemporal_load((const f32x4*)(p + Nsrc));
    }
#pragma unroll
    for (int r = 0; r < 16; ++r) {
#pragma unroll
        for (int j = 0; j < 4; ++j) scr[(nl + j) * 65 + 4 * r + ks] = cvt_pk_bf16(a[r][j], b[r][j]);
    }
    asm volatile("s_waitcnt lgkmcnt(0)" ::: "memory");
#pragma unroll 1
    for (int it = 0; it < 4; ++it) {
        const int pidx = it * 64 + lane, n = pidx >> 2, g = pidx & 3;
        const LAS unsigned* p = scr + n * 65 + 16 * g;
        f32x16 lo, hi;
#pragma unroll
        for (int j = 0; j < 8; ++j) { const unsigned d0 = p[j], d1 = p[8 + j];
            lo[2 * j] = __uint_as_float(d0 << 16); lo[2 * j + 1] = __uint_as_float(d0 & 0xffff0000u); hi[2 * j] = __uint_as_float(d1 << 16); hi[2 * j + 1] = __uint_as_float(d1 & 0xffff0000u); }
        unsigned sb; const u32x6 q = mx6_block(lo, hi, sb);
        unsigned char* o = dst + (size_t)(n0 + n) * K + t * 128 + 16 * g;
        *(u32x4*)o = (u32x4){q[0], q[1], q[2], q[3]}; *(u32x4*)(o + 64) = (u32x4){q[4], q[5], sb, 0u};
    }
    asm volatile("s_waitcnt lgkmcnt(0)" ::: "memory");
}
__device__ __forceinline__ void tr_matrix6c(const float* src, int Nsrc, int K, unsigned char* dst, int Ndst, LAS unsigned* scr, int lane, int gw, int NGW, int& cursor) {
    const int nb = Ndst / 64, items = (K / 128) * nb;
    int it = (gw - (cursor % NGW) + NGW) % NGW;
    for (; it < items; it += NGW) tr_item6c(src, Nsrc, K, dst, it / nb, (it % nb) * 64, scr, lane);
    cursor += items;
}
__device__ __forceinline__ void tr_matrix6(const float* src, const float* src2, int Nsrc, unsigned char* dst, int Ndst, LAS unsigned* scr, int lane, int gw, int NGW, int& cursor) {
    const int nb = Ndst / 64, items = 16 * nb;
    int it = (gw - (cursor % NGW) + NGW) % NGW;
    for (; it < items; it += NGW) {
        const int t = it / nb, n0 = (it % nb) * 64, tile = n0 >> 8, j0 = n0 & 255;
        tr_item6(j0 < 128 ? src : src2, Nsrc, dst, t, n0, 128 * tile + (j0 & 127), scr, lane);
    }
    cursor += items;
}
__device__ __forceinline__ void tr_matrix8(const float* src, const float* src2, int Nsrc, int K, unsigned char* dst, int Ndst, int inter, float scale, LAS unsigned* scr, int lane, int gw, int NGW, int& cursor) {
    const int nb = Ndst / 64, items = (K / 256) * nb;
    int it = (gw - (cursor % NGW) + NGW) % NGW;
    for (; it < items; it += NGW) {
        const int kb = it / nb, n0 = (it % nb) * 64;
        if (inter) { const int tile = n0 >> 8, j0 = n0 & 255; tr_item8(j0 < 128 ? src : src2, Nsrc, K, dst, kb * 256, n0, 128 * tile + (j0 & 127), scale, scr, lane); }
        else tr_item8(src, Nsrc, K, dst, kb * 256, n0, n0, scale, scr, lane);
    }
    cursor += items;
}
__device__ __forceinline__ void tr_matrix(const float* src, const float* src2, int Nsrc, int K, bf16_t* dst, int Ndst, int kind, const float* gain, const float* gain2,
                                          LAS unsigned* scr, int lane, int gw, int NGW, int& cursor) {
    const int nb = Ndst / 64, items = (K / 128) * nb;
    int it = (gw - (cursor % NGW) + NGW) % NGW;
    for (; it < items; it += NGW) {
        const int kb = it / nb, n0 = (it % nb) * 64;
        if (kind == 3) { const int tile = n0 >> 8, j0 = n0 & 255; tr_item(j0 < 128 ? src : src2, Nsrc, K, dst, kb * 128, n0, 0, 128 * tile + (j0 & 127) - n0, nullptr, nullptr, scr, lane); }
        else tr_item(src, Nsrc, K, dst, kb * 128, n0, kind, 0, gain, gain2, scr, lane);
    }
    cursor += items;
}

constexpr int MOE_GU_ITEMS = 16 * (2 * FFE / 64), MOE_D_ITEMS = (FFE / 128) * (D / 64), MOE_E_ITEMS = MOE_GU_ITEMS + MOE_D_ITEMS, MOE_ITEMS = NE * MOE_E_ITEMS;
__device__ __forceinline__ void moe_conv_item(const Args& args, int j, LAS unsigned* scr, int lane) {
    const int e = j / MOE_E_ITEMS, r = j - e * MOE_E_ITEMS;
    if (r < MOE_GU_ITEMS) {
        constexpr int nb = 2 * FFE / 64;
        const int t = r / nb, n0 = (r % nb) * 64, tile = n0 >> 8, j0 = n0 & 255;
        tr_item6((j0 < 128 ? args.in[16] : args.in[17]) + (size_t)e * D * FFE, FFE, args.ws + WS_WMGU + (size_t)e * 2 * FFE * D, t, n0, 128 * tile + (j0 & 127), scr, lane);
    } else {
        const int r2 = r - MOE_GU_ITEMS, t = r2 / (D / 64), n0 = (r2 % (D / 64)) * 64;
        tr_item6c(args.in[18] + (size_t)e * FFE * D, D, FFE, args.ws + WS_WMD + (size_t)e * D * FFE, t, n0, scr, lane);
    }
}
__device__ __forceinline__ void moe_conv_burst(const Args& args, LAS unsigned char* lds, int part, int nparts) {
    const int tid = tid_opaque(), lane = tid & 63, wave = tid >> 6, gw = blockIdx.x * NWAVES + wave, NGW = gridDim.x * NWAVES;
    LAS unsigned* scr = (LAS unsigned*)(lds + wave * 16640);
    const int per = (MOE_ITEMS + NGW - 1) / NGW, i0 = per * part / nparts, i1 = per * (part + 1) / nparts;
    __syncthreads();
    for (int i = i0; i < i1; ++i) { const int j = gw + i * NGW; if (j < MOE_ITEMS) moe_conv_item(args, j, scr, lane); }
    __syncthreads();
}

__device__ __forceinline__ void ln_row(f32x4 (&v)[8], const float* __restrict__ g, const float* __restrict__ b, int lane, float& mean_o, float& rstd_o) {
    float s = 0.f;
#pragma unroll
    for (int j = 0; j < 8; ++j) s += (v[j][0] + v[j][1]) + (v[j][2] + v[j][3]);
    const float mean = wave_sum(s) * (1.f / D); float s2 = 0.f;
#pragma unroll
    for (int j = 0; j < 8; ++j) { v[j] = v[j] - mean; s2 += (v[j][0] * v[j][0] + v[j][1] * v[j][1]) + (v[j][2] * v[j][2] + v[j][3] * v[j][3]); }
    const float rstd = 1.f / sqrtf(wave_sum(s2) * (1.f / D) + LN_EPS); mean_o = mean; rstd_o = rstd;
#pragma unroll
    for (int j = 0; j < 8; ++j) { const f32x4 gg = *((const f32x4*)g + lane + 64 * j), bb = *((const f32x4*)b + lane + 64 * j); v[j] = v[j] * rstd * gg + bb; }
}

#define WSP(T, off) ((T*)(args.ws + (off)))
#define IN(k) (lo <= (k) && (k) < hi)
#define SEAM(k) do { if (IN(k) && IN((k) + 1)) { XcdBarrier b_; b_.bar = WSP(unsigned, WS_CTL) + CW_BAR; b_.x = xb_xcc_id(); b_.st = (volatile LAS unsigned*)(lds + MISC_OFF) + 8; xcd_barrier(b_); } } while (0)

__device__ __forceinline__ int moe_unit_table(const int* moemeta, int NT, LAS int* utab) {
    const int tid = tid_opaque();
    pg8::MoeOrder Mo;
#pragma unroll
    for (int e = 0; e <= NE; ++e) Mo.pb[e] = moemeta[e];
    Mo.NT = NT; Mo.G = gridDim.x; Mo.c = blockIdx.x; Mo.nwg = Mo.pb[NE] * NT;
    if (tid < 64) { pg8::Unit u; u.pm = 0; u.pn = 0; u.aux = 0; Mo.next(tid, u); utab[4 * tid] = u.pm; utab[4 * tid + 1] = u.pn; utab[4 * tid + 2] = u.aux; }
    __syncthreads();
    const int left = Mo.nwg - Mo.c; int n = left <= 0 ? 0 : (left + Mo.G - 1) / Mo.G;
    return __builtin_amdgcn_readfirstlane(n < 64 ? n : 64);
}
__device__ __forceinline__ f32x4 tail_sum(const bf16_t* yp, int t, int d, int lane, int SK) {
    f32x4 acc = {0.f, 0.f, 0.f, 0.f};
    for (int q = 0; q < SK; ++q) { const u32x2 a = *((const u32x2*)(yp + ((size_t)(q * 128 + t - 1) * 256 + (d & 255)) * 256) + lane);
        acc += (f32x4){__uint_as_float(a.x << 16), __uint_as_float(a.x & 0xffff0000u), __uint_as_float(a.y << 16), __uint_as_float(a.y & 0xffff0000u)}; }
    return acc;
}
__device__ __forceinline__ int moe_tail_split(int nwg, int G, int& Rf, int& Tn) {
    Rf = nwg / G; Tn = nwg - Rf * G;
    return Tn == 0 ? 1 : (Tn * 7 <= G ? 7 : (Tn * 4 <= G ? 4 : (Tn * 2 <= G ? 2 : 1)));
}
__device__ __forceinline__ int moe_unit_table_k(const int* moemeta, int NT, LAS int* utab, unsigned char* tailmap) {
    const int tid = tid_opaque();
    pg8::MoeOrder Mo;
#pragma unroll
    for (int e = 0; e <= NE; ++e) Mo.pb[e] = moemeta[e];
    Mo.NT = NT; Mo.G = gridDim.x; Mo.c = blockIdx.x; Mo.nwg = Mo.pb[NE] * NT;
    int Rf, Tn; const int SK = moe_tail_split(Mo.nwg, Mo.G, Rf, Tn);
    const int R = Rf < 63 ? Rf : 63;
    const bool piece = SK > 1 ? (Mo.c < Tn * SK) : (Mo.c < Tn);
    if (tid < 64) {
        long Lq = -1; int kx = 0, mark = 0;
        if (tid < R) Lq = (long)tid * Mo.G + Mo.c;
        else if (tid == R && piece) {
            if (SK == 1) Lq = (long)Rf * Mo.G + Mo.c;
            else { const int j = Mo.c / SK, q = Mo.c - j * SK; Lq = (long)Rf * Mo.G + j; kx = (1 + j) | (q << 8) | (SK << 16); mark = (q == 0) ? 1 + j : 0; }
        }
        pg8::Unit u; u.pm = 0; u.pn = 0; u.aux = 0; u.kx = 0;
        if (Lq >= 0) Mo.at(Lq, u);
        if (mark) tailmap[u.pm * 8 + u.aux] = (unsigned char)mark;
        utab[4 * tid] = u.pm; utab[4 * tid + 1] = u.pn; utab[4 * tid + 2] = u.aux; utab[4 * tid + 3] = kx;
    }
    __syncthreads();
    return __builtin_amdgcn_readfirstlane(R + (piece ? 1 : 0));
}
template <int L>
__device__ __forceinline__ void layer_phases(const Args& args, LAS unsigned char* lds, char* lds_gen, int lo, int hi) {
    constexpr int pb = 1 + 10 * L;
    if (IN(pb + 0)) {
        const int G = gridDim.x, bx = blockIdx.x;
        pg8::Gemm g{WSP(const bf16_t, WS_XB), WSP(const bf16_t, WS_WIN + L * SZ_WIN), D}; pg8::StaticOrder So; So.init(S, 2048, G, bx);
        pg8::EpiInProj E{WSP(bf16_t, WS_CQ), WSP(bf16_t, WS_CKV), WSP(bf16_t, WS_KPE), WSP(bf16_t, WS_QS), WSP(bf16_t, WS_KS), WSP(bf16_t, WS_VS), WSP(float, WS_PARTQ), WSP(float, WS_PARTKV),
                         WSP(const float, WS_COSM), WSP(const float, WS_SINM), WSP(const float, WS_COSS), WSP(const float, WS_SINS)};
        pg8::gemm_phase<pg8::EpiInProj, pg8::StaticOrder, true, true>(lds, g, So, E);
    }
    SEAM(pb + 0);
    if (IN(pb + 1)) {
        const int G = gridDim.x, bx = blockIdx.x;
        LAS int* utab = (LAS int*)(lds + MISC_OFF + 1024);
        LAS int* ucnt = (LAS int*)(lds + MISC_OFF + 1024 + 3072);
        if (tid_opaque() == 0) {
            int nl = 0, nq = 0, nk = 0;
            if (G == 256) {
                if (bx < 128) { utab[0] = bx >> 1; utab[1] = 8 + (bx & 1); utab[2] = 8 + (bx & 1); nl = 1; utab[128] = bx >> 3; utab[129] = bx & 7; utab[130] = bx & 7; nk = 1; }
                else { const int c = bx - 128;
                    for (int i = 0; i < 3; ++i) { const int u = 3 * c + i; utab[64 + 4 * i] = u / 6; utab[65 + 4 * i] = u % 6; utab[66 + 4 * i] = u % 6; }
                    nq = 3;
                    for (int i = 0; i < 3; ++i) { const int u = 128 + 3 * c + i; utab[128 + 4 * i] = u >> 3; utab[129 + 4 * i] = u & 7; utab[130 + 4 * i] = u & 7; }
                    nk = 3; }
            } else {
                for (int u = bx; u < 128 && nl < 16; u += G, ++nl) { utab[4 * nl] = u >> 1; utab[4 * nl + 1] = 8 + (u & 1); utab[4 * nl + 2] = 8 + (u & 1); }
                for (int u = bx; u < 384 && nq < 16; u += G, ++nq) { utab[64 + 4 * nq] = u / 6; utab[65 + 4 * nq] = u % 6; utab[66 + 4 * nq] = u % 6; }
                for (int u = bx; u < 512 && nk < 16; u += G, ++nk) { utab[128 + 4 * nk] = u >> 3; utab[129 + 4 * nk] = u & 7; utab[130 + 4 * nk] = u & 7; }
            }
            ucnt[0] = nl; ucnt[1] = nq; ucnt[2] = nk;
        }
        __syncthreads();
        { pg8::TableOrder To{utab, __builtin_amdgcn_readfirstlane(ucnt[0])};
          pg8::Gemm g{WSP(const bf16_t, WS_XB), WSP(const bf16_t, WS_WIN + L * SZ_WIN), D};
          pg8::EpiInProj E{WSP(bf16_t, WS_CQ), WSP(bf16_t, WS_CKV), WSP(bf16_t, WS_KPE), WSP(bf16_t, WS_QS), WSP(bf16_t, WS_KS), WSP(bf16_t, WS_VS), WSP(float, WS_PARTQ), WSP(float, WS_PARTKV),
                           WSP(const float, WS_COSM), WSP(const float, WS_SINM), WSP(const float, WS_COSS), WSP(const float, WS_SINS)};
          pg8::gemm_phase<pg8::EpiInProj, pg8::TableOrder, true, true>(lds, g, To, E); }
        { pg8::TableOrder To{utab + 64, __builtin_amdgcn_readfirstlane(ucnt[1])};
          pg8::Gemm g{WSP(const bf16_t, WS_CQ), WSP(const bf16_t, WS_WQ + L * SZ_WQ), QLORA};
          pg8::EpiQ E{WSP(bf16_t, WS_Q), WSP(const float, WS_PARTQ), WSP(const float, WS_COSM), WSP(const float, WS_SINM)};
          pg8::gemm_phase<pg8::EpiQ, pg8::TableOrder, true, true>(lds, g, To, E); }
        { pg8::TableOrder To{utab + 128, __builtin_amdgcn_readfirstlane(ucnt[2])};
          pg8::Gemm g{WSP(const bf16_t, WS_CKV), WSP(const bf16_t, WS_WKV + L * SZ_WKV), KVLORA};
          pg8::EpiKV E{WSP(bf16_t, WS_KV), WSP(const float, WS_PARTKV)};
          pg8::gemm_phase<pg8::EpiKV, pg8::TableOrder, true, true>(lds, g, To, E); }
    }
    SEAM(pb + 1);
    if (IN(pb + 2)) {
        const int G = gridDim.x, bx = blockIdx.x;
        const int slot = bx % 3; bool pending = true;
        for (int step = 0; ; ++step) {
            const int u = bx + step * G; const bool more = u < 512;
            if (pending && (step == slot || !more)) { moe_conv_burst(args, lds, L, DEPTH); pending = false; }
            if (!more) break;
            const int r = u / 256, c = u % 256, head = 4 * r + ((c & 7) >> 1), qblk = (c >> 3) + 32 * (c & 1);
            att::attn_body<192, false, QCOLS, KVCOLS, 64, KVCOLS, D>(WSP(const bf16_t, WS_Q) + (size_t)qblk * 256 * QCOLS + head * 192, WSP(const bf16_t, WS_KV) + head * 256, WSP(const bf16_t, WS_KPE),
                WSP(const bf16_t, WS_KV) + head * 256 + 128, WSP(bf16_t, WS_OBUF) + (size_t)qblk * 256 * D + head * 128, WSP(float, WS_PARTO) + (size_t)qblk * 256 * 16 + head, qblk * 256, 0, S / 64, SCALE_MLA, 0.f, (LAS char*)lds);
        }
        for (int u = bx; u < 512; u += G) {
            const int head = u >> 6, qblk = u & 63;
            int t0 = 4 * qblk - 2, t1 = 4 * qblk + 5; if (t0 < 0) t0 = 0; if (t1 > S / 64 - 1) t1 = S / 64 - 1;
            const float sk = (args.in[6] + L * 8)[head];
            att::attn_body<128, true, 1024, 256, 64, 256, D>(WSP(const bf16_t, WS_QS) + (size_t)qblk * 256 * 1024 + head * 128, WSP(const bf16_t, WS_KS) + (head >> 2) * 128, nullptr, WSP(const bf16_t, WS_VS) + (head >> 2) * 128,
                WSP(bf16_t, WS_OBUF) + (size_t)qblk * 256 * D + 1024 + head * 128, WSP(float, WS_PARTO) + (size_t)qblk * 256 * 16 + 8 + head, qblk * 256, t0 * 64, t1 - t0 + 1, SCALE_SWA, sk / SCALE_SWA, (LAS char*)lds);
        }
    }
    SEAM(pb + 2);
    if (IN(pb + 4)) {
        const int G = gridDim.x, bx = blockIdx.x;
        pg8::Gemm g{WSP(const bf16_t, WS_OBUF), WSP(const bf16_t, WS_WOUT + L * SZ_WOUT), D}; pg8::StaticOrder So; So.init(S, D, G, bx);
        if constexpr (L == 0) { pg8::EpiOutProj<false> E{args.in[0], WSP(float, WS_XA), WSP(const float, WS_PARTO), nullptr, nullptr, nullptr}; pg8::gemm_phase<pg8::EpiOutProj<false>, pg8::StaticOrder, true, true>(lds, g, So, E); }
        else { pg8::EpiOutProj<true> E{WSP(const float, WS_XA), WSP(float, WS_XA), WSP(const float, WS_PARTO), WSP(const float, WS_ST2), args.in[19] + (L - 1) * D, args.in[20] + (L - 1) * D};
               pg8::gemm_phase<pg8::EpiOutProj<true>, pg8::StaticOrder, true, true>(lds, g, So, E); }
    }
    SEAM(pb + 4);
    if (IN(pb + 5)) {
        const int tid = tid_opaque(), lane = tid & 63, wave = tid >> 6, G = gridDim.x, bx = blockIdx.x;
        const float* lg = args.in[10] + L * D; const float* lb = args.in[11] + L * D;
        float* XA = WSP(float, WS_XA); unsigned* X8 = WSP(unsigned, WS_X8);
        const int RPW = (S + G - 1) / G, r0 = bx * RPW, r1 = (r0 + RPW < S) ? r0 + RPW : S;
        LAS float* wr_l = (LAS float*)lds; LAS int* hist = (LAS int*)(lds + 65536);
        if (L == 1) { const float* wrg = args.in[15]; for (int i = tid; i < D * NE; i += 512) wr_l[i] = wrg[i]; if (tid < NE) hist[tid] = 0; __syncthreads(); }
        for (int row = r0 + wave; row < r1; row += NWAVES) {
            f32x4 v[8]; float* xr = XA + (size_t)row * D;
#pragma unroll
            for (int j = 0; j < 8; ++j) v[j] = *((const f32x4*)xr + lane + 64 * j);
            float mu_, rs_; ln_row(v, lg, lb, lane, mu_, rs_);
            if (lane == 0) { float* st = WSP(float, WS_ST1); st[2 * row] = mu_; st[2 * row + 1] = rs_; }
            { f32x16 lo, hi;
#pragma unroll
              for (int j = 0; j < 4; ++j)
#pragma unroll
                  for (int c = 0; c < 4; ++c) { lo[4 * j + c] = v[j][c]; hi[4 * j + c] = v[4 + j][c]; }
              unsigned sb; const u32x6 q = mx6_block(lo, hi, sb);
              unsigned char* o = (unsigned char*)X8 + (size_t)row * D + (lane >> 2) * 128 + 16 * (lane & 3);
              *(u32x4*)o = (u32x4){q[0], q[1], q[2], q[3]}; *(u32x4*)(o + 64) = (u32x4){q[4], q[5], sb, 0u}; }
            if (L == 1) {
                float q0 = 0.f, q1 = 0.f, q2 = 0.f, q3 = 0.f, q4 = 0.f, q5 = 0.f, q6 = 0.f, q7 = 0.f;
#pragma unroll
                for (int j = 0; j < 8; ++j)
#pragma unroll
                    for (int k = 0; k < 4; ++k) { const LAS f32x4* w = (const LAS f32x4*)(wr_l + (size_t)(4 * (lane + 64 * j) + k) * NE); const f32x4 w0 = w[0], w1 = w[1]; const float xv = v[j][k];
                        q0 += xv * w0[0]; q1 += xv * w0[1]; q2 += xv * w0[2]; q3 += xv * w0[3]; q4 += xv * w1[0]; q5 += xv * w1[1]; q6 += xv * w1[2]; q7 += xv * w1[3]; }
                q0 = wave_sum(q0); q1 = wave_sum(q1); q2 = wave_sum(q2); q3 = wave_sum(q3); q4 = wave_sum(q4); q5 = wave_sum(q5); q6 = wave_sum(q6); q7 = wave_sum(q7);
                int e0 = 0; float l0 = q0;
                if (q1 > l0) { l0 = q1; e0 = 1; } if (q2 > l0) { l0 = q2; e0 = 2; } if (q3 > l0) { l0 = q3; e0 = 3; } if (q4 > l0) { l0 = q4; e0 = 4; } if (q5 > l0) { l0 = q5; e0 = 5; } if (q6 > l0) { l0 = q6; e0 = 6; } if (q7 > l0) { l0 = q7; e0 = 7; }
                int e1 = -1; float l1 = -3.0e38f;
                if (e0 != 0 && q0 > l1) { l1 = q0; e1 = 0; } if (e0 != 1 && q1 > l1) { l1 = q1; e1 = 1; } if (e0 != 2 && q2 > l1) { l1 = q2; e1 = 2; } if (e0 != 3 && q3 > l1) { l1 = q3; e1 = 3; }
                if (e0 != 4 && q4 > l1) { l1 = q4; e1 = 4; } if (e0 != 5 && q5 > l1) { l1 = q5; e1 = 5; } if (e0 != 6 && q6 > l1) { l1 = q6; e1 = 6; } if (e0 != 7 && q7 > l1) { l1 = q7; e1 = 7; }
                const float t = __expf(l1 - l0), g0 = 1.0f / (1.0f + t), g1 = t / (1.0f + t);
                if (lane == 0) { int* sel = WSP(int, WS_SEL); float* gate = WSP(float, WS_GATE); sel[2 * row] = e0; sel[2 * row + 1] = e1; gate[2 * row] = g0; gate[2 * row + 1] = g1;
                    __hip_atomic_fetch_add(hist + e0, 1, __ATOMIC_RELAXED, __HIP_MEMORY_SCOPE_WORKGROUP); __hip_atomic_fetch_add(hist + e1, 1, __ATOMIC_RELAXED, __HIP_MEMORY_SCOPE_WORKGROUP); }
            }
        }
        if (L == 1) { __syncthreads(); if (tid < NE) WSP(int, WS_WGCNT)[bx * NE + tid] = hist[tid]; }
    }
    SEAM(pb + 5);
    if constexpr (L == 0) {
        if (IN(pb + 7)) {
            const int G = gridDim.x, bx = blockIdx.x;
            pg8::Gemm g{WSP(const bf16_t, WS_X8), WSP(const bf16_t, WS_WGU), D}; pg8::StaticOrder So; So.init(S, 2 * FF, G, bx);
            pg8::EpiSwiglu6 E{WSP(unsigned char, WS_H), FF};
            pg8::gemm_phase<pg8::EpiSwiglu6, pg8::StaticOrder, true, true, 2>(lds, g, So, E);
        }
        SEAM(pb + 7);
        if (IN(pb + 8)) {
            const int G = gridDim.x, bx = blockIdx.x;
            pg8::Gemm g{WSP(const bf16_t, WS_H), WSP(const bf16_t, WS_WD), FF}; pg8::StaticOrder So; So.init(S, D, G, bx);
            pg8::EpiResidLN E{WSP(const float, WS_XA), WSP(float, WS_XA), 1.0f, WSP(const float, WS_ST1), args.in[10] + L * D, args.in[11] + L * D};
            pg8::gemm_phase<pg8::EpiResidLN, pg8::StaticOrder, true, true, 2>(lds, g, So, E);
        }
        SEAM(pb + 8);
        if (IN(pb + 9)) {
            const int tid = tid_opaque(), lane = tid & 63, gw = blockIdx.x * NWAVES + (tid >> 6), NGW = gridDim.x * NWAVES;
            const float* lg = args.in[19] + L * D; const float* lb = args.in[20] + L * D; float* XA = WSP(float, WS_XA); bf16_t* XB = WSP(bf16_t, WS_XB);
            for (int row = gw; row < S; row += NGW) {
                f32x4 v[8]; float* xr = XA + (size_t)row * D;
#pragma unroll
                for (int j = 0; j < 8; ++j) v[j] = *((const f32x4*)xr + lane + 64 * j);
                float mu_, rs_; ln_row(v, lg, lb, lane, mu_, rs_);
                if (lane == 0) { float* st = WSP(float, WS_ST2); st[2 * row] = mu_; st[2 * row + 1] = rs_; }
#pragma unroll
                for (int j = 0; j < 8; ++j) *((u32x2*)(XB + (size_t)row * D) + lane + 64 * j) = pg8::pack4(v[j]);
            }
        }
        SEAM(pb + 9);
    } else {
        if (IN(pb + 6)) {
            const int tid = tid_opaque(), lane = tid & 63, wave = tid >> 6, G = gridDim.x, bx = blockIdx.x;
            const int RPW = (S + G - 1) / G, r0 = bx * RPW, r1 = (r0 + RPW < S) ? r0 + RPW : S, na = 2 * (r1 - r0);
            LAS int* tab = (LAS int*)lds;
            LAS int* basee = (LAS int*)(lds + 32768);
            LAS int* asel = (LAS int*)(lds + 33024);
            LAS int* adst = (LAS int*)(lds + 35072);
            const int* wgcnt = WSP(const int, WS_WGCNT); const int* sel = WSP(const int, WS_SEL);
            for (int i = tid; i < G * NE; i += 512) tab[i] = wgcnt[i];
            for (int i = tid; i < na; i += 512) asel[i] = sel[2 * r0 + i];
            __syncthreads();
            if (tid < NE) { int tot = 0, pre = 0; for (int w = 0; w < G; ++w) { const int c = tab[w * NE + tid]; pre += (w < bx) ? c : 0; tot += c; } basee[32 + tid] = tot; basee[40 + tid] = pre; }
            __syncthreads();
            if (tid == 0) { int p = 0; for (int e = 0; e < NE; ++e) { basee[8 + e] = p; basee[e] = 256 * p + basee[40 + e]; p += (basee[32 + e] + 255) >> 8; } basee[16] = p;
                if (bx == 0) { int* moemeta = WSP(int, WS_MOEMETA); for (int e = 0; e <= NE; ++e) moemeta[e] = basee[8 + e]; } }
            __syncthreads();
            if (tid < NE) { int rk = basee[tid]; for (int i = 0; i < na; ++i) if (asel[i] == tid) adst[i] = rk++; }
            __syncthreads();
            int* dest = WSP(int, WS_DEST); const unsigned char* X8 = WSP(const unsigned char, WS_X8); unsigned char* xs = WSP(unsigned char, WS_XS);
            for (int i = tid; i < na; i += 512) dest[2 * r0 + i] = adst[i];
            if (bx < NE) {
                const int rb = 256 * basee[8 + bx] + basee[32 + bx], re = 256 * basee[9 + bx];
                for (int i = rb * 128 + tid; i < re * 128; i += 512) ((u32x4*)xs)[i] = (u32x4){0u, 0u, 0u, 0u};
            }
            for (int a = wave; a < na; a += NWAVES) { const u32x4* s4 = (const u32x4*)(X8 + (size_t)(r0 + (a >> 1)) * D); u32x4* d4 = (u32x4*)(xs + (size_t)adst[a] * D);
#pragma unroll
                for (int j = 0; j < 2; ++j) d4[lane + 64 * j] = s4[lane + 64 * j]; }
        }
        SEAM(pb + 6);
        if (IN(pb + 7)) {
            LAS int* utab = (LAS int*)(lds + MISC_OFF + 1024);
            const int nun = moe_unit_table(WSP(const int, WS_MOEMETA), 2 * FFE / 256, utab);
            pg8::TableOrder To{utab, nun};
            pg8::Gemm g{WSP(const bf16_t, WS_XS), WSP(const bf16_t, WS_WMGU), D};
            pg8::EpiSwiglu6 E{WSP(unsigned char, WS_H), FFE};
            for (int rep = 0; rep < PROBE_MOEUP; ++rep) pg8::gemm_phase<pg8::EpiSwiglu6, pg8::TableOrder, true, true, 2>(lds, g, To, E);
        }
        SEAM(pb + 7);
        if (IN(pb + 8)) {
            LAS int* utab = (LAS int*)(lds + MISC_OFF + 1024);
            const int nun = moe_unit_table_k(WSP(const int, WS_MOEMETA), D / 256, utab, WSP(unsigned char, WS_TAILMAP));
            pg8::TableOrderK To{utab, nun};
            pg8::Gemm g{WSP(const bf16_t, WS_H), WSP(const bf16_t, WS_WMD), FFE};
            pg8::EpiBf16OutK E{WSP(bf16_t, WS_XS), WSP(bf16_t, WS_YP)};
            pg8::gemm_phase<pg8::EpiBf16OutK, pg8::TableOrderK, true, true, 2>(lds, g, To, E);
        }
        SEAM(pb + 8);
        if (IN(pb + 9)) {
            const int tid = tid_opaque(), lane = tid & 63, gw = blockIdx.x * NWAVES + (tid >> 6), NGW = gridDim.x * NWAVES;
            const float* lg = args.in[19] + L * D; const float* lb = args.in[20] + L * D;
            const int* dest = WSP(const int, WS_DEST); const float* gate = WSP(const float, WS_GATE); const float* XA = WSP(const float, WS_XA); const bf16_t* ys = WSP(const bf16_t, WS_XS);
            const float* st1 = WSP(const float, WS_ST1); const float* g1p = args.in[10] + L * D; const float* b1p = args.in[11] + L * D;
            for (int row = gw; row < S; row += NGW) {
                const int d0 = dest[2 * row], d1 = dest[2 * row + 1]; const float g0 = gate[2 * row], g1 = gate[2 * row + 1]; const float mu1 = st1[2 * row], rs1 = st1[2 * row + 1];
                f32x4 v[8]; const float* xr = XA + (size_t)row * D; const u32x2* y0 = (const u32x2*)(ys + (size_t)d0 * D); const u32x2* y1 = (const u32x2*)(ys + (size_t)d1 * D);
                const u32x2 m0 = *(const u32x2*)(WSP(const unsigned char, WS_TAILMAP) + (d0 >> 8) * 8), m1 = *(const u32x2*)(WSP(const unsigned char, WS_TAILMAP) + (d1 >> 8) * 8);
                const bool anyt = (m0.x | m0.y | m1.x | m1.y) != 0u;
#pragma unroll
                for (int j = 0; j < 8; ++j) { const f32x4 yv = *((const f32x4*)xr + lane + 64 * j); const f32x4 x = (yv - mu1) * rs1 * *((const f32x4*)g1p + lane + 64 * j) + *((const f32x4*)b1p + lane + 64 * j); const u32x2 a = y0[lane + 64 * j], b = y1[lane + 64 * j];
                    f32x4 fa = {__uint_as_float(a.x << 16), __uint_as_float(a.x & 0xffff0000u), __uint_as_float(a.y << 16), __uint_as_float(a.y & 0xffff0000u)};
                    f32x4 fb = {__uint_as_float(b.x << 16), __uint_as_float(b.x & 0xffff0000u), __uint_as_float(b.y << 16), __uint_as_float(b.y & 0xffff0000u)};
                    if (anyt) {
                        const int t0 = (int)(((j < 4 ? m0.x : m0.y) >> (8 * (j & 3))) & 255u), t1 = (int)(((j < 4 ? m1.x : m1.y) >> (8 * (j & 3))) & 255u);
                        if (t0 | t1) {
                            const int nwg_ = WSP(const int, WS_MOEMETA)[NE] * (D / 256), G_ = gridDim.x, Tn_ = nwg_ - (nwg_ / G_) * G_, SK = Tn_ * 7 <= G_ ? 7 : (Tn_ * 4 <= G_ ? 4 : 2);
                            if (t0) fa = tail_sum(WSP(const bf16_t, WS_YP), t0, d0, lane, SK);
                            if (t1) fb = tail_sum(WSP(const bf16_t, WS_YP), t1, d1, lane, SK);
                        }
                    }
                    v[j] = x * ALPHA + (fa * g0 + fb * g1); }
                float mu_, rs_; ln_row(v, lg, lb, lane, mu_, rs_);
#pragma unroll
                for (int j = 0; j < 8; ++j) *((f32x4*)(args.out + (size_t)row * D) + lane + 64 * j) = v[j];
            }
        }
    }
}

__global__ void __launch_bounds__(NWAVES * 64, 2) fwd(Args args) {
    extern __shared__ __attribute__((aligned(16))) unsigned char lds_raw[];
    LAS unsigned char* lds = (LAS unsigned char*)lds_raw;
    volatile LAS unsigned* MISC = (volatile LAS unsigned*)(lds + MISC_OFF);
    for (int u = tid_opaque(); u < (LDS_BYTES - MISC_OFF) / 4; u += NWAVES * 64) MISC[u] = 0u;
    __syncthreads();
    (void)xcd_barrier_post(WSP(unsigned, WS_CTL) + CW_BAR, MISC + 8);
    const int lo = args.ph_lo, hi = args.ph_hi;

    if (IN(0)) {
        const int tid = tid_opaque(), lane = tid & 63, wave = tid >> 6, G = gridDim.x, bx = blockIdx.x, gw = bx * NWAVES + wave, NGW = G * NWAVES;
        unsigned char* ws = args.ws;
        LAS unsigned* scr = (LAS unsigned*)(lds + wave * 16640);
        for (int rep = 0; rep < PROBE_PRO; ++rep) {
        int cursor = 0;
        for (int l = 0; l < DEPTH; ++l) {
            tr_matrix(args.in[1] + (size_t)l * D * IN_COLS, nullptr, IN_COLS, D, (bf16_t*)(ws + WS_WIN + l * SZ_WIN), IN_PAD, 1, nullptr, nullptr, scr, lane, gw, NGW, cursor);
            tr_matrix(args.in[3] + (size_t)l * QLORA * QCOLS, nullptr, QCOLS, QLORA, (bf16_t*)(ws + WS_WQ + l * SZ_WQ), QCOLS, 2, args.in[2] + l * QLORA, nullptr, scr, lane, gw, NGW, cursor);
            tr_matrix(args.in[5] + (size_t)l * KVLORA * KVCOLS, nullptr, KVCOLS, KVLORA, (bf16_t*)(ws + WS_WKV + l * SZ_WKV), KVCOLS, 0, args.in[4] + l * KVLORA, nullptr, scr, lane, gw, NGW, cursor);
            tr_matrix(args.in[9] + (size_t)l * D * D, nullptr, D, D, (bf16_t*)(ws + WS_WOUT + l * SZ_WOUT), D, 0, args.in[7] + l * 1024, args.in[8] + l * 1024, scr, lane, gw, NGW, cursor);
        }
        tr_matrix6(args.in[12], args.in[13], FF, ws + WS_WGU, 2 * FF, scr, lane, gw, NGW, cursor);
        tr_matrix6c(args.in[14], D, FF, ws + WS_WD, D, scr, lane, gw, NGW, cursor);
        { const f32x4* x4 = (const f32x4*)args.in[0]; u32x2* o2 = (u32x2*)(ws + WS_XB);
          for (size_t i = (size_t)bx * 512 + tid; i < (size_t)S * D / 4; i += (size_t)G * 512) o2[i] = pg8::pack4(x4[i]); }
        { float* coss = (float*)(ws + WS_COSS); float* sins = (float*)(ws + WS_SINS); float* cosm = (float*)(ws + WS_COSM); float* sinm = (float*)(ws + WS_SINM);
          for (int i = bx * 512 + tid; i < S * 64; i += G * 512) { const int pos = i >> 6, k = i & 63; float sn, cs; sincos_acc((float)pos * INVF[k], sn, cs); coss[i] = cs; sins[i] = sn; }
          for (int i = bx * 512 + tid; i < S * 32; i += G * 512) { const int pos = i >> 5, k = i & 31; float sn, cs; sincos_acc((float)pos * INVF[2 * k], sn, cs); cosm[i] = cs; sinm[i] = sn; } }
        }
    }
    SEAM(0);
    layer_phases<0>(args, lds, (char*)lds_raw, lo, hi);
    layer_phases<1>(args, lds, (char*)lds_raw, lo, hi);
}
#undef IN
#undef SEAM

#ifndef MK_SPLIT
#define MK_SPLIT 0
#endif
extern "C" void kernel_launch(void* const* d_in, const int* in_sizes, int n_in, void* d_out, int out_size, void* d_ws, size_t ws_size, hipStream_t stream) {
    static int grid = 0;
    if (grid == 0) {
        if (n_in != 21 || out_size != S * D || ws_size < WS_END2) { fprintf(stderr, "kernel_launch: unexpected shapes: n_in %d out %d ws %zu (need %zu)\n", n_in, out_size, ws_size, (size_t)WS_END2); grid = -1; return; }
        int dev = 0, cus = 0, per_cu = 0;
        if (hipGetDevice(&dev) != hipSuccess || hipDeviceGetAttribute(&cus, hipDeviceAttributeMultiprocessorCount, dev) != hipSuccess) { grid = -1; return; }
        if (hipFuncSetAttribute((const void*)fwd, hipFuncAttributeMaxDynamicSharedMemorySize, LDS_BYTES) != hipSuccess) { fprintf(stderr, "kernel_launch: hipFuncSetAttribute failed\n"); grid = -1; return; }
        if (hipOccupancyMaxActiveBlocksPerMultiprocessor(&per_cu, (const void*)fwd, NWAVES * 64, LDS_BYTES) != hipSuccess || per_cu < 1) fprintf(stderr, "kernel_launch: occupancy query says %d\n", per_cu);
        (void)hipGetLastError();
        grid = cus;
    }
    if (grid < 0) return;
    (void)hipMemsetAsync((char*)d_ws + WS_CTL, 0, CTL_ZERO_BYTES, stream);
    Args a{};
    for (int i = 0; i < 21; ++i) a.in[i] = (const float*)d_in[i];
    a.out = (float*)d_out; a.ws = (unsigned char*)d_ws;
#if MK_SPLIT
    for (int p = 0; p < NPHASE; ++p) { a.ph_lo = p; a.ph_hi = p + 1; hipLaunchKernelGGL(fwd, dim3(grid), dim3(NWAVES * 64), LDS_BYTES, stream, a); }
#else
    a.ph_lo = 0; a.ph_hi = NPHASE; hipLaunchKernelGGL(fwd, dim3(grid), dim3(NWAVES * 64), LDS_BYTES, stream, a);
#endif
    const hipError_t le = hipPeekAtLastError();
    if (le != hipSuccess) fprintf(stderr, "kernel_launch: launch failed: %s\n", hipGetErrorName(le));
}
```

Before: 5.706 ms.

## Run MLA PV product in FP8 with transposed FP8 V cache

The KV-projection epilogue now writes the MLA value half as FP8 into a new transposed per-head buffer (dim-major, sequence contiguous), not bf16. The dense MLA attention loads this FP8 V into a padded LDS tile and computes P·V with the scaled f8f6f4 32x32x64 MFMA. P is packed to FP8 via permlane swaps, with an exp2 offset (PK8) and a tighter rescale threshold to keep P in FP8 range. The aim is to halve V traffic and LDS reads and double PV MFMA throughput. The cost is lower precision, scattered byte-wise transposed stores in the epilogue, and extra workspace.

```diff
diff --git a/kernel.hip b/kernel.hip
--- a/kernel.hip
+++ b/kernel.hip
@@ -56,6 +56,7 @@
 constexpr size_t WS_OBUF = WS_KV + (size_t)S * KVCOLS * 2, WS_ATT_END = WS_OBUF + (size_t)S * D * 2;
 constexpr size_t WS_XS = WS_SCR, WS_H = WS_XS + (size_t)MOE_ROWS * D * 2, WS_END0 = WS_H + (size_t)MOE_ROWS * FFE, WS_END = WS_END0 > WS_ATT_END ? WS_END0 : WS_ATT_END;
 constexpr size_t WS_YP = (WS_END + 255) / 256 * 256, WS_END2 = WS_YP + (size_t)7 * 128 * 65536 * 2;
+constexpr size_t WS_VT = (WS_END2 + 255) / 256 * 256, WS_END3 = WS_VT + (size_t)8 * 128 * S;
 constexpr size_t WS_TAILMAP = WS_CTL + 512 * 1024;
 static_assert(WS_H + (size_t)S * FF <= WS_END, "scratch union");
 static_assert(WS_WIN % 256 == 0 && WS_XA % 256 == 0 && WS_H % 256 == 0 && WS_Q % 256 == 0, "alignment");
@@ -319,7 +320,7 @@
     for (int i = 0; i < 4; ++i) r[i] = __uint_as_float((__float_as_uint(v[i]) + (1u << (22 - B))) & ~((1u << (23 - B)) - 1u));
     return r;
 }
-constexpr int RM_BITS_V = 3;
+
 struct EpiInProj {
     static constexpr int MID_T = -1;
     static constexpr bool PERM = true;
@@ -400,7 +401,7 @@
 struct EpiKV {
     static constexpr int MID_T = -1;
     static constexpr bool PERM = true;
-    bf16_t* kv; const float* partkv;
+    bf16_t* kv; const float* partkv; unsigned char* vt;
     __device__ __forceinline__ void operator()(const f32x4 (&acc)[2][2][4][2], const Unit& u, int wr, int wc, int fr, int fq) const {
         const int row0 = u.pm * BM + wr * 64 + fr;
 #pragma unroll
@@ -408,8 +409,11 @@
 #pragma unroll
             for (int m = 0; m < 4; ++m) { const int row = row0 + ai * HALF + m * 16; const f32x4* p = (const f32x4*)(partkv + (size_t)row * 8); const f32x4 s = p[0] + p[1];
                 const float rs = 1.0f / sqrtf(((s[0] + s[1]) + (s[2] + s[3])) * (1.0f / 256.0f) + RMS_EPS);
-#pragma unroll
-                for (int bj = 0; bj < 2; ++bj) { const int col = u.aux * BM + bj * HALF + wc * 32 + fq * 8; f32x4 k0 = acc[ai][bj][m][0] * rs, k1 = acc[ai][bj][m][1] * rs; if (bj == 0) { k0 = rmant(k0); k1 = rmant(k1); } else { k0 = rmant<RM_BITS_V>(k0); k1 = rmant<RM_BITS_V>(k1); } *(u32x4*)(kv + (size_t)row * KVCOLS + col) = pack8(k0, k1); } }
+                { const int col = u.aux * BM + wc * 32 + fq * 8; *(u32x4*)(kv + (size_t)row * KVCOLS + col) = pack8(rmant(acc[ai][0][m][0] * rs), rmant(acc[ai][0][m][1] * rs)); }
+                { const f32x4 v0 = acc[ai][1][m][0] * rs, v1 = acc[ai][1][m][1] * rs; const unsigned w0 = pk_fp8x4(v0[0], v0[1], v0[2], v0[3]), w1 = pk_fp8x4(v1[0], v1[1], v1[2], v1[3]);
+                  unsigned char* o = vt + ((size_t)(u.aux * 128 + wc * 32 + fq * 8)) * S + row;
+#pragma unroll
+                  for (int i = 0; i < 4; ++i) { o[(size_t)i * S] = (unsigned char)(w0 >> (8 * i)); o[(size_t)(4 + i) * S] = (unsigned char)(w1 >> (8 * i)); } } }
     }
 };
 struct EpiResid {
@@ -572,6 +576,9 @@
 constexpr int NW = 8, QBLK = 32, KVBLK = 64;
 constexpr float THR = 8.f;
 constexpr int PPITCH = 80;
+constexpr int VPITCH = 80;
+constexpr float THR8 = 3.f;
+constexpr float PK8 = 4.f;
 constexpr int SHM_V = KVBLK * 128 * 2, SHM_K = KVBLK * 272, SHM_P = KVBLK * PPITCH;
 constexpr int OFF_V = 0, OFF_K = 3 * SHM_V, OFF_P = OFF_K + 2 * SHM_K,     OFF_WS = OFF_P + 2 * SHM_P, OFF_QP = OFF_WS + NW * 64 * 4, SHM_ATTN = OFF_QP + NW * 4096;
 typedef LAS const char* lptr;
@@ -598,7 +605,7 @@
   constexpr bool R8 = NQ > 8;
   constexpr int NN = 16, NF = NN + (R8 ? 2 : 0);
   float s0 = 0.f, s1 = 0.f, s2 = 0.f, s3 = 0.f;
-  bf16x8 f[NN + PD]; bf16x8 ra[2][2];
+  bf16x8 f[NN + PD]; bf16x8 ra[2][2]; u32x4 pw[2] = {};
   if (DO_QK) {
 #pragma unroll
     for (int n = 0; n < PD; ++n) f[n] = kfrag(kb, n);
@@ -624,27 +631,43 @@
 #pragma unroll
       for (int e = n * 32 / NF; e < (n + 1) * 32 / NF; ++e) { const float v = e < 16 ? P0[e & 15] : P1[e & 15]; if ((e & 3) == 0) s0 += v; else if ((e & 3) == 1) s1 += v; else if ((e & 3) == 2) s2 += v; else s3 += v; }
       PIN(s0); PIN(s1); PIN(s2); PIN(s3);
+      if (R8) {
+        if (n == NF / 8 || n == 3 * NF / 8 || n == 5 * NF / 8 || n == 7 * NF / 8) {
+          const int m = (n == NF / 8) ? 0 : (n == 3 * NF / 8) ? 1 : (n == 5 * NF / 8) ? 2 : 3;
+          const unsigned X = pk_fp8x4(P0[4 * m], P0[4 * m + 1], P0[4 * m + 2], P0[4 * m + 3]), Y = pk_fp8x4(P1[4 * m], P1[4 * m + 1], P1[4 * m + 2], P1[4 * m + 3]);
+          auto r = __builtin_amdgcn_permlane32_swap(X, Y, false, false);
+          pw[m >> 1][2 * (m & 1)] = r[0]; pw[m >> 1][2 * (m & 1) + 1] = r[1]; PIN(pw[m >> 1]);
+          if (m == 1) pa[0] = __builtin_bit_cast(bf16x8, pw[0]);
+          if (m == 3) pa[1] = __builtin_bit_cast(bf16x8, pw[1]);
+        }
+      } else {
       if (n == NF / 8)     { pa[0] = pk4(P0[0], P0[1], P0[2], P0[3], P0[4], P0[5], P0[6], P0[7]); PIN(pa[0]); }
       if (n == 3 * NF / 8) { pa[1] = pk4(P0[8], P0[9], P0[10], P0[11], P0[12], P0[13], P0[14], P0[15]); PIN(pa[1]); }
       if (n == 5 * NF / 8) { pa[2] = pk4(P1[0], P1[1], P1[2], P1[3], P1[4], P1[5], P1[6], P1[7]); PIN(pa[2]); }
       if (n == 7 * NF / 8) { pa[3] = pk4(P1[8], P1[9], P1[10], P1[11], P1[12], P1[13], P1[14], P1[15]); PIN(pa[3]); }
+      }
     }
     SBAR();
   }
   if (DO_FIN) { float ps = (s0 + s1) + (s2 + s3); auto rr = __builtin_amdgcn_permlane32_swap(__float_as_uint(ps), __float_as_uint(ps), false, false);
     ps = __uint_as_float(rr[0]) + __uint_as_float(rr[1]); l_reg = l_reg * alphaP + ps; }
 }
-template <bool MASK, bool DO_PV, bool DO_SM>
+template <bool R8, bool MASK, bool DO_PV, bool DO_SM>
 __device__ __forceinline__ void phaseB(f32x16 (&o)[4], const bf16x8 (&pa)[4], f32x16& C0, f32x16& C1, float& m_reg, float& alpha, lptr vb, float Cs, float thr_raw, int qi, int k0, int hi) {
-  s16x4 vl[16 + PD], vh[16 + PD];
-  if (DO_PV) {
+  s16x4 vl[16 + PD], vh[16 + PD]; bf16x8 fa[4][2];
+  if (DO_PV && !R8) {
 #pragma unroll
     for (int n = 0; n < PD; ++n) { const int d0 = n & 3, ks = n >> 2; vl[n] = vtr(vb + d0 * 512 + ks * 4096); vh[n] = vtr(vb + d0 * 512 + ks * 4096 + 2048); }
   }
+  if (DO_PV && R8) { fa[0][0] = ldk(vb); fa[0][1] = ldk(vb + 16); }
   float mx = -3.0e38f, mnC = 0.f;
 #pragma unroll
   for (int n = 0; n < 16; ++n) {
-    if (DO_PV) {
+    if (DO_PV && R8) {
+      if ((n & 3) == 1 && n < 12) { const int db = (n >> 2) + 1; fa[db][0] = ldk(vb + db * 32 * VPITCH); fa[db][1] = ldk(vb + db * 32 * VPITCH + 16); }
+      if ((n & 3) == 0) { const int db = n >> 2; o[db] = __builtin_amdgcn_mfma_scale_f32_32x32x64_f8f6f4(cat8(fa[db][0], fa[db][1]), cat8(pa[0], pa[1]), o[db], 0, 0, 0, 0x7F7F7F7F, 0, 0x7F7F7F7F); }
+    }
+    if (DO_PV && !R8) {
       const int d0 = n & 3, ks = n >> 2;
       if (n + PD < 16) { const int d1 = (n + PD) & 3, k1 = (n + PD) >> 2; vl[n + PD] = vtr(vb + d1 * 512 + k1 * 4096); vh[n + PD] = vtr(vb + d1 * 512 + k1 * 4096 + 2048); }
       const bf16x8 vf = (bf16x8){vl[n][0], vl[n][1], vl[n][2], vl[n][3], vh[n][0], vh[n][1], vh[n][2], vh[n][3]};
@@ -662,7 +685,7 @@
         const float pmax = fmaxf(__uint_as_float(rr[0]), __uint_as_float(rr[1]));
         const bool keep = __all(pmax - m_reg <= thr_raw);
         const float mn = keep ? m_reg : fmaxf(m_reg, pmax);
-        alpha = __builtin_amdgcn_exp2f((m_reg - mn) * Cs); m_reg = mn; mnC = -mn * Cs; PIN(alpha); PIN(mnC);
+        alpha = __builtin_amdgcn_exp2f((m_reg - mn) * Cs); m_reg = mn; mnC = -mn * Cs + (R8 ? PK8 : 0.f); PIN(alpha); PIN(mnC);
       } else {
 #pragma unroll
         for (int e = (n - 5) * 32 / 11; e < (n - 4) * 32 / 11; ++e) {
@@ -678,7 +701,8 @@
 __device__ __forceinline__ void attn_body(const bf16_t* __restrict__ Qb, const bf16_t* __restrict__ Kb, const bf16_t* __restrict__ Pb, const bf16_t* __restrict__ Vb,
                                           bf16_t* __restrict__ Ob, float* __restrict__ ssq, int q0, int kstart, int NT, float scale, float sink_raw, LAS char* lds) {
   constexpr int NQ = DQK / 16;
-  const float Cs = scale * 1.4426950408889634f, thr_raw = THR / scale;
+  constexpr bool R8 = NQ > 8;
+  const float Cs = scale * 1.4426950408889634f, thr_raw = (R8 ? THR8 : THR) / scale;
   const int tid = tid_opaque(), wid = tid >> 6, lane = tid & 63, r32 = lane & 31, hi = lane >> 5;
   LAS char* V_lds = lds + OFF_V; LAS char* K_lds = lds + OFF_K; LAS char* P_lds = lds + OFF_P;
   LAS float* ws = (LAS float*)(lds + OFF_WS) + wid * 64; LAS float* li_l = ws; LAS float* al_l = ws + 32;
@@ -694,20 +718,21 @@
   }
   const int sr = tid >> 4, sc = (tid & 15) * 8, vst0 = v_st(sr, sc), vst1 = v_st(32 + sr, sc);
   const int pr = tid >> 3, pc = (tid & 7) * 8;
-  const lptr kb0 = (lptr)K_lds + r32 * 272 + hi * 16, pb0 = (lptr)P_lds + r32 * PPITCH + hi * 32, vb0 = (lptr)V_lds + v_rd_base(lane);
+  const lptr kb0 = (lptr)K_lds + r32 * 272 + hi * 16, pb0 = (lptr)P_lds + r32 * PPITCH + hi * 32, vb0 = R8 ? (lptr)V_lds + r32 * VPITCH + hi * 32 : (lptr)V_lds + v_rd_base(lane);
   const int qi = q0 + wid * QBLK + r32;
   bf16x8 vs0, vs1, ks0, ks1; u32x2 ps0;
-  const unsigned voff0 = sr * LDV + sc, voff1 = (32 + sr) * LDV + sc, koff0 = sr * LDK + sc, koff1 = (32 + sr) * LDK + sc, poff = pr * LDP + pc;
-#define SLOAD(k0) do { const bf16_t* Vt = Vb + (long)(k0) * LDV; const bf16_t* Kt = Kb + (long)(k0) * LDK; \
-    vs0 = *reinterpret_cast<const bf16x8*>(Vt + voff0); vs1 = *reinterpret_cast<const bf16x8*>(Vt + voff1); \
+  const unsigned voff0 = sr * LDV + sc, voff1 = (32 + sr) * LDV + sc, koff0 = sr * LDK + sc, koff1 = (32 + sr) * LDK + sc, poff = pr * LDP + pc, voff8 = (unsigned)(tid >> 2) * LDV + (tid & 3) * 16;
+#define SLOAD(k0) do { const bf16_t* Kt = Kb + (long)(k0) * LDK; \
+    if (R8) { vs0 = *reinterpret_cast<const bf16x8*>((const unsigned char*)Vb + (long)(k0) + voff8); } \
+    else { const bf16_t* Vt = Vb + (long)(k0) * LDV; vs0 = *reinterpret_cast<const bf16x8*>(Vt + voff0); vs1 = *reinterpret_cast<const bf16x8*>(Vt + voff1); } \
     ks0 = *reinterpret_cast<const bf16x8*>(Kt + koff0); ks1 = *reinterpret_cast<const bf16x8*>(Kt + koff1); \
     if (NQ > 8) { const unsigned char* Pt = (const unsigned char*)Pb + (long)(k0) * LDP; ps0 = *reinterpret_cast<const u32x2*>(Pt + poff); } } while (0)
-#define SWRITE(kb_, vo_) do { *(LAS bf16x8*)(V_lds + (vo_) + vst0) = vs0; *(LAS bf16x8*)(V_lds + (vo_) + vst1) = vs1; \
+#define SWRITE(kb_, vo_) do { if (R8) { *(LAS bf16x8*)(V_lds + (vo_) + (tid >> 2) * VPITCH + (tid & 3) * 16) = vs0; } else { *(LAS bf16x8*)(V_lds + (vo_) + vst0) = vs0; *(LAS bf16x8*)(V_lds + (vo_) + vst1) = vs1; } \
     *(LAS bf16x8*)(K_lds + (kb_) * SHM_K + sr * 272 + sc * 2) = ks0; *(LAS bf16x8*)(K_lds + (kb_) * SHM_K + (32 + sr) * 272 + sc * 2) = ks1; \
     if (NQ > 8) *(LAS u32x2*)(P_lds + (kb_) * SHM_P + pr * PPITCH + pc) = ps0; } while (0)
 #define SWAIT() asm volatile("s_waitcnt vmcnt(0)" ::: "memory")
-#define RESC(a) do { if (__any((a) < 1.f)) { if (hi == 0) al_l[r32] = (a); asm volatile("s_waitcnt lgkmcnt(0)" ::: "memory"); \
-    _Pragma("unroll") for (int d = 0; d < 4; ++d) _Pragma("unroll") for (int r = 0; r < 16; ++r) o[d][r] *= al_l[crow(r, hi)]; } } while (0)
+#define RESC(a) do { if (__any((a) < 1.f)) { if (R8) { _Pragma("unroll") for (int d = 0; d < 4; ++d) o[d] *= (a); } else { if (hi == 0) al_l[r32] = (a); asm volatile("s_waitcnt lgkmcnt(0)" ::: "memory"); \
+    _Pragma("unroll") for (int d = 0; d < 4; ++d) _Pragma("unroll") for (int r = 0; r < 16; ++r) o[d][r] *= al_l[crow(r, hi)]; } } } while (0)
 #define ROTV() do { const int t_ = vprev; vprev = vcur; vcur = vnext; vnext = t_; } while (0)
   f32x16 pA0, pA1, pB0, pB1; float alA = 1.f, alB = 1.f; bf16x8 pa[4];
   int vprev = 0, vcur = SHM_V, vnext = 2 * SHM_V;
@@ -715,25 +740,35 @@
   SLOAD(kstart + KVBLK);
   phaseA<NQ, true, false>(pA0, pA1, pA0, pA1, 1.f, l_reg, pa, kb0, pb0, rq, qr);
   SWAIT(); SWRITE(1, SHM_V);
-  phaseB<MASK, false, true>(o, pa, pA0, pA1, m_reg, alA, vb0, Cs, thr_raw, qi, kstart, hi);
+  phaseB<R8, MASK, false, true>(o, pa, pA0, pA1, m_reg, alA, vb0, Cs, thr_raw, qi, kstart, hi);
   __syncthreads();
   for (int j = 1; j + 1 < NT; j += 2) {
     SBAR(); SLOAD(kstart + (j + 1) * KVBLK); SBAR();
     phaseA<NQ, true, true>(pB0, pB1, pA0, pA1, alA, l_reg, pa, kb0 + SHM_K, pb0 + SHM_P, rq, qr);
     SWAIT(); SWRITE(0, vnext);
-    phaseB<MASK, true, true>(o, pa, pB0, pB1, m_reg, alB, vb0 + vprev, Cs, thr_raw, qi, kstart + j * KVBLK, hi);
+    phaseB<R8, MASK, true, true>(o, pa, pB0, pB1, m_reg, alB, vb0 + vprev, Cs, thr_raw, qi, kstart + j * KVBLK, hi);
     RESC(alB); ROTV(); __syncthreads();
     SBAR(); if (j + 2 < NT) SLOAD(kstart + (j + 2) * KVBLK); SBAR();
     phaseA<NQ, true, true>(pA0, pA1, pB0, pB1, alB, l_reg, pa, kb0, pb0, rq, qr);
     if (j + 2 < NT) { SWAIT(); SWRITE(1, vnext); }
-    phaseB<MASK, true, true>(o, pa, pA0, pA1, m_reg, alA, vb0 + vprev, Cs, thr_raw, qi, kstart + (j + 1) * KVBLK, hi);
+    phaseB<R8, MASK, true, true>(o, pa, pA0, pA1, m_reg, alA, vb0 + vprev, Cs, thr_raw, qi, kstart + (j + 1) * KVBLK, hi);
     RESC(alA); ROTV(); __syncthreads();
   }
   SBAR(); phaseA<NQ, true, true>(pB0, pB1, pA0, pA1, alA, l_reg, pa, kb0 + SHM_K, pb0 + SHM_P, rq, qr);
-  phaseB<MASK, true, true>(o, pa, pB0, pB1, m_reg, alB, vb0 + vprev, Cs, thr_raw, qi, kstart + (NT - 1) * KVBLK, hi);
+  phaseB<R8, MASK, true, true>(o, pa, pB0, pB1, m_reg, alB, vb0 + vprev, Cs, thr_raw, qi, kstart + (NT - 1) * KVBLK, hi);
   RESC(alB); ROTV();
   phaseA<NQ, false, true>(pA0, pA1, pB0, pB1, alB, l_reg, pa, kb0, pb0, rq, qr);
-  phaseB<MASK, true, false>(o, pa, pA0, pA1, m_reg, alA, vb0 + vprev, Cs, thr_raw, qi, 0, hi);
+  phaseB<R8, MASK, true, false>(o, pa, pA0, pA1, m_reg, alA, vb0 + vprev, Cs, thr_raw, qi, 0, hi);
+  if (R8) {
+    const float rl = __builtin_amdgcn_rcpf(l_reg); float sq = 0.f; bf16_t* Orow = Ob + (long)(wid * QBLK + r32) * LDO + 4 * hi;
+#pragma unroll
+    for (int db = 0; db < 4; ++db)
+#pragma unroll
+      for (int g = 0; g < 4; ++g) { const float v0 = o[db][4 * g] * rl, v1 = o[db][4 * g + 1] * rl, v2 = o[db][4 * g + 2] * rl, v3 = o[db][4 * g + 3] * rl; sq += (v0 * v0 + v1 * v1) + (v2 * v2 + v3 * v3);
+        u32x2 w; w.x = cvt_pk_bf16(v0, v1); w.y = cvt_pk_bf16(v2, v3); *(u32x2*)(Orow + db * 32 + 8 * g) = w; }
+    auto rr = __builtin_amdgcn_permlane32_swap(__float_as_uint(sq), __float_as_uint(sq), false, false); sq = __uint_as_float(rr[0]) + __uint_as_float(rr[1]);
+    if (hi == 0) ssq[(long)(wid * QBLK + r32) * 16] = sq;
+  } else {
   if (hi == 0) li_l[r32] = l_reg; asm volatile("s_waitcnt lgkmcnt(0)" ::: "memory");
   bf16_t* Ow = Ob + (long)(wid * QBLK) * LDO;
 #pragma unroll
@@ -743,6 +778,7 @@
 #pragma unroll
     for (int s = 1; s < 32; s <<= 1) sq += __shfl_xor(sq, s);
     if (r32 == 0) ssq[(long)(wid * QBLK + orow) * 16] = sq; }
+  }
   __syncthreads();
 #undef SLOAD
 #undef SWRITE
@@ -1068,7 +1104,7 @@
           pg8::gemm_phase<pg8::EpiQ, pg8::TableOrder, true, true>(lds, g, To, E); }
         { pg8::TableOrder To{utab + 128, __builtin_amdgcn_readfirstlane(ucnt[2])};
           pg8::Gemm g{WSP(const bf16_t, WS_CKV), WSP(const bf16_t, WS_WKV + L * SZ_WKV), KVLORA};
-          pg8::EpiKV E{WSP(bf16_t, WS_KV), WSP(const float, WS_PARTKV)};
+          pg8::EpiKV E{WSP(bf16_t, WS_KV), WSP(const float, WS_PARTKV), WSP(unsigned char, WS_VT)};
           pg8::gemm_phase<pg8::EpiKV, pg8::TableOrder, true, true>(lds, g, To, E); }
     }
     SEAM(pb + 1);
@@ -1080,8 +1116,8 @@
             if (pending && (step == slot || !more)) { moe_conv_burst(args, lds, L, DEPTH); pending = false; }
             if (!more) break;
             const int r = u / 256, c = u % 256, head = 4 * r + ((c & 7) >> 1), qblk = (c >> 3) + 32 * (c & 1);
-            att::attn_body<192, false, QCOLS, KVCOLS, 64, KVCOLS, D>(WSP(const bf16_t, WS_Q) + (size_t)qblk * 256 * QCOLS + head * 192, WSP(const bf16_t, WS_KV) + head * 256, WSP(const bf16_t, WS_KPE),
-                WSP(const bf16_t, WS_KV) + head * 256 + 128, WSP(bf16_t, WS_OBUF) + (size_t)qblk * 256 * D + head * 128, WSP(float, WS_PARTO) + (size_t)qblk * 256 * 16 + head, qblk * 256, 0, S / 64, SCALE_MLA, 0.f, (LAS char*)lds);
+            att::attn_body<192, false, QCOLS, KVCOLS, 64, S, D>(WSP(const bf16_t, WS_Q) + (size_t)qblk * 256 * QCOLS + head * 192, WSP(const bf16_t, WS_KV) + head * 256, WSP(const bf16_t, WS_KPE),
+                (const bf16_t*)(args.ws + WS_VT + (size_t)head * 128 * S), WSP(bf16_t, WS_OBUF) + (size_t)qblk * 256 * D + head * 128, WSP(float, WS_PARTO) + (size_t)qblk * 256 * 16 + head, qblk * 256, 0, S / 64, SCALE_MLA, 0.f, (LAS char*)lds);
         }
         for (int u = bx; u < 512; u += G) {
             const int head = u >> 6, qblk = u & 63;
@@ -1293,7 +1329,7 @@
 extern "C" void kernel_launch(void* const* d_in, const int* in_sizes, int n_in, void* d_out, int out_size, void* d_ws, size_t ws_size, hipStream_t stream) {
     static int grid = 0;
     if (grid == 0) {
-        if (n_in != 21 || out_size != S * D || ws_size < WS_END2) { fprintf(stderr, "kernel_launch: unexpected shapes: n_in %d out %d ws %zu (need %zu)\n", n_in, out_size, ws_size, (size_t)WS_END2); grid = -1; return; }
+        if (n_in != 21 || out_size != S * D || ws_size < WS_END3) { fprintf(stderr, "kernel_launch: unexpected shapes: n_in %d out %d ws %zu (need %zu)\n", n_in, out_size, ws_size, (size_t)WS_END3); grid = -1; return; }
         int dev = 0, cus = 0, per_cu = 0;
         if (hipGetDevice(&dev) != hipSuccess || hipDeviceGetAttribute(&cus, hipDeviceAttributeMultiprocessorCount, dev) != hipSuccess) { grid = -1; return; }
         if (hipFuncSetAttribute((const void*)fwd, hipFuncAttributeMaxDynamicSharedMemorySize, LDS_BYTES) != hipSuccess) { fprintf(stderr, "kernel_launch: hipFuncSetAttribute failed\n"); grid = -1; return; }
```

Measured after the change: 5.373 ms. -5.8%, faster.
